# Performance work log

Hardware: AMD Instinct MI355X
Metric: run time of the kernel (lower is better)

## Reference

```python
"""Hybrid parallel-branch decoder block (1 layer).

Residual stream x: (BATCH, SEQ, D_MODEL) float32; positions: (BATCH, SEQ) int32.
Layer:  h = RMSNorm(x)
        z = h @ W_in  -> [pool channels | q | k | v | gate_pool | gate_attn]
        a = multi-scale causal pooling mixer (4 groups, windows 2/4/8/16, pool - x,
            per-group linear map, per-channel scale)            -> D_MODEL wide
        b = sliding-window GQA (window 128, QK-norm, partial rotary, learned sinks)
                                                                -> D_MODEL wide
        x = x + W_out (sigmoid(gate_pool) * a + sigmoid(gate_attn) * b)
        x = x + ConvGLU-FFN(RMSNorm(x))   (up-proj -> causal depthwise conv w=3 -> SiLU gate -> down)
Output: (BATCH, SEQ, D_MODEL).
"""
import jax, jax.numpy as jnp
from jax import lax

D_MODEL = 1024
BATCH = 8
SEQ = 4096
DEPTH = 1

POOL_WINDOWS = (2, 4, 8, 16)
N_POOL_GROUPS = len(POOL_WINDOWS)
POOL_WIDTH = D_MODEL
POOL_GROUP = POOL_WIDTH // N_POOL_GROUPS
HEAD_DIM = 64
N_Q_HEADS = D_MODEL // HEAD_DIM
N_KV_HEADS = 2
GQA_GROUP = N_Q_HEADS // N_KV_HEADS
WINDOW = 128
BLOCK = 128
ROPE_DIM = HEAD_DIM // 4
ROPE_THETA = 500000.0
Q_WIDTH = N_Q_HEADS * HEAD_DIM
KV_WIDTH = N_KV_HEADS * HEAD_DIM
D_FF = 2816
CONV_WIDTH = 3
EPS = 1e-6
IN_WIDTH = POOL_WIDTH + Q_WIDTH + 2 * KV_WIDTH + 2 * D_MODEL


def rmsnorm(x, g):
    xf = x.astype(jnp.float32)
    r = lax.rsqrt(jnp.mean(xf * xf, axis=-1, keepdims=True) + EPS)
    return (xf * r * g.astype(jnp.float32)).astype(x.dtype)


def partial_rope(x, positions):
    half = ROPE_DIM // 2
    inv_freq = ROPE_THETA ** (-jnp.arange(0, ROPE_DIM, 2, dtype=jnp.float32) / ROPE_DIM)
    ang = positions.astype(jnp.float32)[..., None] * inv_freq
    cos = jnp.cos(ang)[:, :, None, :]
    sin = jnp.sin(ang)[:, :, None, :]
    xf = x.astype(jnp.float32)
    x1, x2, xp = xf[..., :half], xf[..., half:ROPE_DIM], xf[..., ROPE_DIM:]
    out = jnp.concatenate([x1 * cos - x2 * sin, x2 * cos + x1 * sin, xp], axis=-1)
    return out.astype(x.dtype)


def pool_mixer(u, w_pool, pool_scale):
    B, S, _ = u.shape
    ug = u.reshape(B, S, N_POOL_GROUPS, POOL_GROUP).astype(jnp.float32)
    cs = jnp.cumsum(ug, axis=1)
    t = jnp.arange(S, dtype=jnp.float32)
    pooled = []
    for g, w in enumerate(POOL_WINDOWS):
        csg = cs[:, :, g]
        shifted = jnp.pad(csg, ((0, 0), (w, 0), (0, 0)))[:, :S]
        count = jnp.minimum(t + 1.0, float(w))[None, :, None]
        pooled.append((csg - shifted) / count)
    pooled = jnp.stack(pooled, axis=2) - ug
    mixed = jnp.einsum('bsgc,gcd->bsgd', pooled.astype(u.dtype), w_pool)
    return mixed.reshape(B, S, POOL_WIDTH) * pool_scale


def swa_sink_attention(q, k, v, sinks):
    B, S = q.shape[0], q.shape[1]
    nb = S // BLOCK
    qb = q.reshape(B, nb, BLOCK, N_KV_HEADS, GQA_GROUP, HEAD_DIM)

    def band(t):
        tb = t.reshape(B, nb, BLOCK, N_KV_HEADS, HEAD_DIM)
        prev = jnp.pad(tb, ((0, 0), (1, 0), (0, 0), (0, 0), (0, 0)))[:, :-1]
        return jnp.concatenate([prev, tb], axis=2)

    kb, vb = band(k), band(v)
    s = jnp.einsum('bnqhgd,bnkhd->bhgnqk', qb, kb,
                   preferred_element_type=jnp.float32)
    q_pos = jnp.arange(BLOCK)[:, None] + BLOCK
    k_pos = jnp.arange(2 * BLOCK)[None, :]
    rel_ok = (k_pos <= q_pos) & (q_pos - k_pos < WINDOW)
    blk_ok = (jnp.arange(nb)[:, None, None] > 0) | (k_pos[None] >= BLOCK)
    mask = rel_ok[None] & blk_ok
    s = jnp.where(mask, s, -jnp.inf)
    sink = sinks.astype(jnp.float32).reshape(1, N_KV_HEADS, GQA_GROUP, 1, 1, 1)
    m = jnp.maximum(jnp.max(s, axis=-1, keepdims=True), sink)
    p = jnp.exp(s - m)
    denom = jnp.sum(p, axis=-1, keepdims=True) + jnp.exp(sink - m)
    probs = (p / denom).astype(v.dtype)
    out = jnp.einsum('bhgnqk,bnkhd->bnqhgd', probs, vb)
    return out.reshape(B, S, Q_WIDTH)


def causal_depthwise_conv(u, w, b):
    S = u.shape[1]
    up = jnp.pad(u, ((0, 0), (CONV_WIDTH - 1, 0), (0, 0)))
    y = b
    for j in range(CONV_WIDTH):
        y = y + w[j] * up[:, j:j + S]
    return y


def setup_inputs(seed: int = 0) -> dict:
    key = jax.random.key(seed)
    ks = jax.random.split(key, 18)
    f32 = jnp.float32
    nrm = lambda k, shape, s: jax.random.normal(k, shape, f32) * s
    x = jax.random.normal(ks[0], (BATCH, SEQ, D_MODEL), f32)
    offsets = jax.random.randint(ks[1], (BATCH, 1), 0, 1024, dtype=jnp.int32)
    positions = offsets + jnp.arange(SEQ, dtype=jnp.int32)[None, :]
    return {
        "x": x,
        "positions": positions,
        "attn_norm": 1.0 + nrm(ks[2], (DEPTH, D_MODEL), 0.05),
        "w_in": nrm(ks[3], (DEPTH, D_MODEL, IN_WIDTH), D_MODEL ** -0.5),
        "b_gate": nrm(ks[4], (DEPTH, 2 * D_MODEL), 0.1),
        "w_pool": nrm(ks[5], (DEPTH, N_POOL_GROUPS, POOL_GROUP, POOL_GROUP), POOL_GROUP ** -0.5),
        "pool_scale": 1.0 + nrm(ks[6], (DEPTH, POOL_WIDTH), 0.1),
        "q_norm": 1.0 + nrm(ks[7], (DEPTH, HEAD_DIM), 0.05),
        "k_norm": 1.0 + nrm(ks[8], (DEPTH, HEAD_DIM), 0.05),
        "sinks": nrm(ks[9], (DEPTH, N_Q_HEADS), 0.5),
        "w_out": nrm(ks[10], (DEPTH, D_MODEL, D_MODEL), D_MODEL ** -0.5),
        "ffn_norm": 1.0 + nrm(ks[11], (DEPTH, D_MODEL), 0.05),
        "w_up": nrm(ks[12], (DEPTH, D_MODEL, 2 * D_FF), D_MODEL ** -0.5),
        "conv_w": nrm(ks[13], (DEPTH, CONV_WIDTH, 2 * D_FF), CONV_WIDTH ** -0.5),
        "conv_b": nrm(ks[14], (DEPTH, 2 * D_FF), 0.02),
        "w_down": nrm(ks[15], (DEPTH, D_FF, D_MODEL), D_FF ** -0.5),
    }


def reference(x, positions, attn_norm, w_in, b_gate, w_pool, pool_scale, q_norm, k_norm,
              sinks, w_out, ffn_norm, w_up, conv_w, conv_b, w_down):
    B, S, _ = x.shape
    scale = HEAD_DIM ** -0.5
    for l in range(DEPTH):
        h = rmsnorm(x, attn_norm[l])
        z = h @ w_in[l]
        o1 = POOL_WIDTH
        o2 = o1 + Q_WIDTH
        o3 = o2 + KV_WIDTH
        o4 = o3 + KV_WIDTH
        u_pool = z[..., :o1]
        q = z[..., o1:o2].reshape(B, S, N_Q_HEADS, HEAD_DIM)
        k = z[..., o2:o3].reshape(B, S, N_KV_HEADS, HEAD_DIM)
        v = z[..., o3:o4].reshape(B, S, N_KV_HEADS, HEAD_DIM)
        gates = jax.nn.sigmoid((z[..., o4:] + b_gate[l]).astype(jnp.float32)).astype(x.dtype)
        g_pool, g_attn = gates[..., :D_MODEL], gates[..., D_MODEL:]

        a = pool_mixer(u_pool, w_pool[l], pool_scale[l])

        q = partial_rope(rmsnorm(q, q_norm[l]), positions) * scale
        k = partial_rope(rmsnorm(k, k_norm[l]), positions)
        b = swa_sink_attention(q, k, v, sinks[l])

        x = x + (g_pool * a + g_attn * b) @ w_out[l]

        h = rmsnorm(x, ffn_norm[l])
        up = causal_depthwise_conv(h @ w_up[l], conv_w[l], conv_b[l])
        gate, val = up[..., :D_FF], up[..., D_FF:]
        x = x + (jax.nn.silu(gate) * val) @ w_down[l]
    return x
```

## Files before the change

### kernel.hip

```cpp
#include <hip/hip_runtime.h>
#include <cstdio>
#include <cstdint>
#include <cmath>

#ifndef MK_N_LAUNCHES
#define MK_N_LAUNCHES 1
#endif

constexpr int DM = 1024, NBATCH = 8, SEQ = 4096, M = NBATCH * SEQ;
constexpr int NIN = 4352, DFF = 2816, NUP = 2 * DFF;
constexpr int ZQ = 1024, ZK = 2048, ZV = 2176, ZG = 2304;
constexpr float EPS = 1e-6f, LOG2E = 1.4426950408889634f;

#define GAS __attribute__((address_space(1)))
#define LAS __attribute__((address_space(3)))
typedef unsigned short bf16_t;
typedef unsigned v4u __attribute__((ext_vector_type(4)));
typedef float f32x4 __attribute__((ext_vector_type(4)));
typedef short bf16x8 __attribute__((ext_vector_type(8)));
typedef GAS unsigned gu32;
#define RLX_AGENT __ATOMIC_RELAXED, __HIP_MEMORY_SCOPE_AGENT
#define LDS_WAIT() asm volatile("s_waitcnt lgkmcnt(0)" ::: "memory")
#define VM_WAIT() asm volatile("s_waitcnt vmcnt(0)" ::: "memory")

__device__ __forceinline__ unsigned f2bf(float f) { unsigned u = __builtin_bit_cast(unsigned, f); return (u + 0x7fffu + ((u >> 16) & 1u)) >> 16; }
typedef float f32x2_t __attribute__((ext_vector_type(2))); typedef __bf16 bf16x2_t __attribute__((ext_vector_type(2)));
__device__ __forceinline__ unsigned pk2(float lo, float hi) { f32x2_t v = {lo, hi}; bf16x2_t b = __builtin_convertvector(v, bf16x2_t); return __builtin_bit_cast(unsigned, b); }
__device__ __forceinline__ float bflo(unsigned w) { return __uint_as_float(w << 16); }
__device__ __forceinline__ float bfhi(unsigned w) { return __uint_as_float(w & 0xffff0000u); }
__device__ __forceinline__ void unpack8(const v4u w, float (&f)[8]) { f[0] = bflo(w.x); f[1] = bfhi(w.x); f[2] = bflo(w.y); f[3] = bfhi(w.y); f[4] = bflo(w.z); f[5] = bfhi(w.z); f[6] = bflo(w.w); f[7] = bfhi(w.w); }
__device__ __forceinline__ v4u pack8(const float (&f)[8]) { v4u w; w.x = pk2(f[0], f[1]); w.y = pk2(f[2], f[3]); w.z = pk2(f[4], f[5]); w.w = pk2(f[6], f[7]); return w; }
__device__ __forceinline__ float sigmoidf_(float x) { return __builtin_amdgcn_rcpf(1.f + __builtin_amdgcn_exp2f(-x * LOG2E)); }

namespace pg8 {
constexpr int BM = 256, BK = 64, HALF = 128, HTB = HALF * BK * 2, STAGE_BYTES = 8 * HTB, NXCD = 8, WGM = 8;
__host__ __device__ __forceinline__ int lds_byte(int r, int c) { const int st = (r >> 4) * 2 + (c >> 5), rr = r & 15, cc = c & 31, ob = rr * 64 + cc * 2; return st * 1024 + (ob ^ (((ob >> 9) & 1) << 5)); }
__host__ __device__ __forceinline__ void stage_rc(int b, int& R, int& C) { const int st = b / 1024, sb = b % 1024, swz = sb ^ (((sb >> 9) & 1) << 5); R = (st >> 1) * 16 + swz / 64; C = (st & 1) * 32 + (swz % 64) / 2; }
__host__ __device__ __forceinline__ int perm32(int rho) { const int n = rho >> 4, i = rho & 15; return 8 * (i >> 2) + 4 * n + (i & 3); }

struct Unit { const char* a; const char* b; int pm, pn; };
struct Gemm { int lda, ldb, K; size_t hstepA, hstepB; };

struct TileOrder {
    int nM, nN, nwg, G, c; const char* A; const char* B; size_t sA, sB, sApn;
    __device__ void init(int nM_, int nN_, int G_, int c_, const void* A_, const void* B_, size_t sA_, size_t sB_, size_t sApn_) { nM = nM_; nN = nN_; nwg = nM * nN; G = G_; c = c_; A = (const char*)A_; B = (const char*)B_; sA = sA_; sB = sB_; sApn = sApn_; }
    __device__ bool next(int i, Unit& u) const {
        const long L = (long)i * G + c; if (L >= nwg) return false;
        int wgid = (int)L; { const int q = nwg / NXCD, r = nwg % NXCD, xcd = wgid % NXCD, off = wgid / NXCD; wgid = (xcd < r ? xcd * (q + 1) : r * (q + 1) + (xcd - r) * q) + off; }
        const int nig = WGM * nN, gid = wgid / nig, fm = gid * WGM, gsz = (nM - fm) < WGM ? (nM - fm) : WGM;
        u.pm = fm + ((wgid % nig) % gsz); u.pn = (wgid % nig) / gsz;
        u.a = A + (size_t)u.pm * sA + (size_t)u.pn * sApn; u.b = B + (size_t)u.pn * sB; return true;
    }
};

template <int BMODE> __device__ __forceinline__ int mapB(int R) { return BMODE == 1 ? ((R & ~31) + perm32(R & 31)) : (BMODE == 2 ? (64 * (R >> 5) + perm32(R & 31)) : R); }
template <int AMODE> __device__ __forceinline__ int mapA(int R) { return AMODE == 1 ? (128 * (R >> 6) + 8 * (R & 15) + ((R >> 4) & 3)) : R; }

template <class Epi, class Sched, bool ALIGN_EPI>
__device__ __forceinline__ void gemm_phase(LAS unsigned char* lds, const Gemm g, const Sched& S, const Epi& E) {
    const int tid = threadIdx.x, wid = __builtin_amdgcn_readfirstlane(tid >> 6), lane = tid & 63, wr = wid >> 2, wc = wid & 3, fr = lane & 15, fq = lane >> 4;
    const int nt = g.K / BK;
    unsigned voffA[2], voffB[2];
#pragma unroll
    for (int i = 0; i < 2; ++i) { int R, C; stage_rc(tid * 16 + i * 8192, R, C); const int Rb = mapB<Epi::BMODE>(R);
        voffA[i] = (unsigned)(mapA<Epi::AMODE>(R) * g.lda + C) * 2u; voffB[i] = (unsigned)(Rb * g.ldb + C) * 2u; }
    const size_t kstep = (size_t)(BK * 2);
    const size_t hstepA = g.hstepA, hstepB = g.hstepB;
    const unsigned ldsw = (unsigned)wid * 1024u;
    const int aoff = lds_byte(wr * 64 + fr, fq * 8), boff = lds_byte(wc * 32 + fr, fq * 8);
#define PG8_SA(b, h) (((b) * 2 + (h)) * HTB)
#define PG8_SB(b, h) ((4 + (b) * 2 + (h)) * HTB)
#define PG8_STAGE(bufoff, gbase, voff) do { _Pragma("unroll") for (int _i = 0; _i < 2; ++_i) \
        __builtin_amdgcn_global_load_lds((const unsigned*)((const char*)(gbase) + (voff)[_i]), (LAS unsigned*)(lds + (bufoff) + ldsw + _i * 8192), 16, 0, 0); } while (0)
#define PG8_LDA(dst, b, h) do { _Pragma("unroll") for (int m = 0; m < 4; ++m) _Pragma("unroll") for (int k = 0; k < 2; ++k) dst[m][k] = *(const LAS bf16x8*)(lds + PG8_SA(b, h) + aoff + m * 2048 + k * 1024); } while (0)
#define PG8_LDB(dst, b, h) do { _Pragma("unroll") for (int n = 0; n < 2; ++n) _Pragma("unroll") for (int k = 0; k < 2; ++k) dst[n][k] = *(const LAS bf16x8*)(lds + PG8_SB(b, h) + boff + n * 2048 + k * 1024); } while (0)
#define PG8_MMA(ai, bj, At, Bt) do { __builtin_amdgcn_s_setprio(1); _Pragma("unroll") for (int m = 0; m < 4; ++m) _Pragma("unroll") for (int n = 0; n < 2; ++n) _Pragma("unroll") for (int k = 0; k < 2; ++k) \
        acc[ai][bj][m][n] = __builtin_amdgcn_mfma_f32_16x16x32_bf16(Bt[n][k], At[m][k], acc[ai][bj][m][n], 0, 0, 0); __builtin_amdgcn_s_setprio(0); } while (0)
#define PG8_WAIT_V(n) asm volatile("s_waitcnt vmcnt(" #n ")" ::: "memory")
#define PG8_WAIT_L(n) asm volatile("s_waitcnt lgkmcnt(" #n ")" ::: "memory")
#define PG8_BAR __builtin_amdgcn_s_barrier()
#define PG8_SCHED __builtin_amdgcn_sched_barrier(0)
    Unit cur, nxt; int ui = 0;
    if (!S.next(0, cur)) return;
    f32x4 acc[2][2][4][2];
#pragma unroll
    for (int a = 0; a < 2; ++a)
#pragma unroll
        for (int b = 0; b < 2; ++b)
#pragma unroll
            for (int m = 0; m < 4; ++m)
#pragma unroll
                for (int n = 0; n < 2; ++n) acc[a][b][m][n] = (f32x4){0.f, 0.f, 0.f, 0.f};
    bf16x8 At[4][2], B0[2][2], B1[2][2];
    const char* cA = cur.a; const char* cB = cur.b;
    PG8_STAGE(PG8_SB(0, 0), cB, voffB); PG8_STAGE(PG8_SB(0, 1), cB + hstepB, voffB); PG8_STAGE(PG8_SA(0, 0), cA, voffA); PG8_STAGE(PG8_SA(0, 1), cA + hstepA, voffA);
    if (wr == 1) PG8_BAR;
    PG8_WAIT_V(2); PG8_BAR;
    PG8_STAGE(PG8_SB(1, 0), cB + kstep, voffB); PG8_STAGE(PG8_SA(1, 0), cA + kstep, voffA); PG8_STAGE(PG8_SB(1, 1), cB + hstepB + kstep, voffB);
    PG8_WAIT_V(6); PG8_BAR;
    for (;;) {
        const bool has_next = S.next(ui + 1, nxt);
        const char* nA = has_next ? nxt.a : cA; const char* nB = has_next ? nxt.b : cB;
        for (int t = 0; t < nt; t += 2) {
            const bool last = (t == nt - 2);
            const char* a1 = cA + (size_t)(t + 1) * kstep;
            const char* a2 = last ? nA : cA + (size_t)(t + 2) * kstep; const char* b2 = last ? nB : cB + (size_t)(t + 2) * kstep;
            const char* a3 = a2 + kstep; const char* b3 = b2 + kstep;
            PG8_LDB(B0, 0, 0); PG8_LDB(B1, 0, 1); PG8_SCHED; PG8_LDA(At, 0, 0); PG8_STAGE(PG8_SA(1, 1), a1 + hstepA, voffA);
            PG8_WAIT_V(8); PG8_WAIT_L(0); PG8_BAR; PG8_MMA(0, 0, At, B0); PG8_MMA(0, 1, At, B1); PG8_BAR; PG8_SCHED;
            PG8_LDA(At, 0, 1); PG8_STAGE(PG8_SB(0, 0), b2, voffB); PG8_STAGE(PG8_SB(0, 1), b2 + hstepB, voffB); PG8_STAGE(PG8_SA(0, 0), a2, voffA);
            PG8_WAIT_V(8); PG8_WAIT_L(0); PG8_BAR; PG8_MMA(1, 0, At, B0); PG8_MMA(1, 1, At, B1); PG8_BAR; PG8_SCHED;
            PG8_LDB(B0, 1, 0); PG8_LDB(B1, 1, 1); PG8_SCHED; PG8_LDA(At, 1, 0); PG8_STAGE(PG8_SA(0, 1), a2 + hstepA, voffA);
            PG8_WAIT_V(8); PG8_WAIT_L(0); PG8_BAR; PG8_MMA(0, 0, At, B0); PG8_MMA(0, 1, At, B1); PG8_BAR; PG8_SCHED;
            PG8_LDA(At, 1, 1); PG8_STAGE(PG8_SB(1, 0), b3, voffB); PG8_STAGE(PG8_SB(1, 1), b3 + hstepB, voffB); PG8_STAGE(PG8_SA(1, 0), a3, voffA);
            PG8_WAIT_V(8); PG8_WAIT_L(0); PG8_BAR; PG8_MMA(1, 0, At, B0); PG8_MMA(1, 1, At, B1); PG8_BAR; PG8_SCHED;
        }
        if constexpr (ALIGN_EPI) { if (wr == 0) PG8_BAR; }
        E(acc, cur, wr, wc, fr, fq);
        if (!has_next) break;
#pragma unroll
        for (int a = 0; a < 2; ++a)
#pragma unroll
            for (int b = 0; b < 2; ++b)
#pragma unroll
                for (int m = 0; m < 4; ++m)
#pragma unroll
                    for (int n = 0; n < 2; ++n) acc[a][b][m][n] = (f32x4){0.f, 0.f, 0.f, 0.f};
        cur = nxt; cA = nA; cB = nB; ++ui;
        if constexpr (ALIGN_EPI) { if (wr == 1) PG8_BAR; }
    }
    PG8_WAIT_V(0);
    if constexpr (!ALIGN_EPI) { if (wr == 0) PG8_BAR; }
    PG8_BAR;
#undef PG8_SA
#undef PG8_SB
#undef PG8_STAGE
#undef PG8_LDA
#undef PG8_LDB
#undef PG8_MMA
#undef PG8_WAIT_V
#undef PG8_WAIT_L
#undef PG8_BAR
#undef PG8_SCHED
}

struct EpiIn {
    static constexpr int BMODE = 2, AMODE = 0;
    const float* r1; const float* qn; const float* kn; const float* bg; bf16_t* U; bf16_t* Q; bf16_t* Kb; bf16_t* Vb; bf16_t* G; const float* TAB; int fl;
    __device__ __forceinline__ void operator()(const f32x4 (&acc)[2][2][4][2], const Unit& u, int wr, int wc, int fr, int fq) const {
        if (fl & 2) return;
        const int row0 = u.pm * BM + wr * 64 + fr, hc = wc * 64 + 8 * fq, pn = u.pn;
        int mode, ld, coloff; bf16_t* base; const float* par = nullptr; float qs = 1.f; bool rope = false;
        if (pn < 4) { mode = 0; base = U; ld = DM; coloff = pn * 256 + hc; }
        else if (pn < 8) { mode = 1; base = Q; ld = DM; coloff = (pn - 4) * 256 + hc; par = qn + 8 * fq; qs = 0.125f * LOG2E; }
        else if (pn == 8) { if (wc < 2) { mode = 1; base = Kb; ld = 128; coloff = hc; par = kn + 8 * fq; rope = true; } else { mode = 0; base = Vb; ld = 128; coloff = hc - 128; } }
        else { mode = 2; base = G; ld = 2 * DM; coloff = (pn - 9) * 256 + hc; par = bg + coloff; }
        float rs[8];
#pragma unroll
        for (int e = 0; e < 8; ++e) rs[e] = r1[row0 + (e >> 2) * HALF + (e & 3) * 16];
        f32x4 pv[2][2];
#pragma unroll
        for (int bj = 0; bj < 2; ++bj)
#pragma unroll
            for (int n = 0; n < 2; ++n) pv[bj][n] = par ? *(const f32x4*)(par + 32 * bj + 4 * n) : (f32x4){0.f, 0.f, 0.f, 0.f};
        asm volatile("" : "+v"(rs[0]), "+v"(rs[1]), "+v"(rs[2]), "+v"(rs[3]), "+v"(rs[4]), "+v"(rs[5]), "+v"(rs[6]), "+v"(rs[7]));
        asm volatile("" : "+v"(pv[0][0]), "+v"(pv[0][1]), "+v"(pv[1][0]), "+v"(pv[1][1]));
#pragma unroll
        for (int e = 0; e < 8; ++e) { const int ai = e >> 2, m = e & 3; const int row = row0 + ai * HALF + m * 16;
            f32x4 v[2][2];
#pragma unroll
            for (int bj = 0; bj < 2; ++bj)
#pragma unroll
                for (int n = 0; n < 2; ++n) v[bj][n] = acc[ai][bj][m][n] * rs[e];
            if (mode == 1) { float ss = 0.f;
#pragma unroll
                for (int bj = 0; bj < 2; ++bj)
#pragma unroll
                    for (int n = 0; n < 2; ++n) ss += (v[bj][n][0] * v[bj][n][0] + v[bj][n][1] * v[bj][n][1]) + (v[bj][n][2] * v[bj][n][2] + v[bj][n][3] * v[bj][n][3]);
                ss += __shfl_xor(ss, 16); ss += __shfl_xor(ss, 32);
                const float rr = qs * __builtin_amdgcn_rsqf(ss * (1.f / 64.f) + EPS);
#pragma unroll
                for (int bj = 0; bj < 2; ++bj)
#pragma unroll
                    for (int n = 0; n < 2; ++n) v[bj][n] = v[bj][n] * rr * pv[bj][n];
                if (rope) {
                    f32x4 p0, p1;
#pragma unroll
                    for (int j = 0; j < 4; ++j) { p0[j] = __shfl_xor(v[0][0][j], 16); p1[j] = __shfl_xor(v[0][1][j], 16); }
                    if (fq < 2) { const float* tb = TAB + (size_t)row * 16; const f32x4 c0 = *(const f32x4*)tb, c1 = *(const f32x4*)(tb + 4), s0 = *(const f32x4*)(tb + 8), s1 = *(const f32x4*)(tb + 12);
                        const float sg = fq == 0 ? -1.f : 1.f; v[0][0] = v[0][0] * c0 + sg * (p0 * s0); v[0][1] = v[0][1] * c1 + sg * (p1 * s1); } } }
            else if (mode == 2) {
#pragma unroll
                for (int bj = 0; bj < 2; ++bj)
#pragma unroll
                    for (int n = 0; n < 2; ++n)
#pragma unroll
                        for (int j = 0; j < 4; ++j) v[bj][n][j] = v[bj][n][j] + pv[bj][n][j]; }
            bf16_t* rowp = base + (size_t)row * ld + coloff;
#pragma unroll
            for (int bj = 0; bj < 2; ++bj) { v4u w; w.x = pk2(v[bj][0][0], v[bj][0][1]); w.y = pk2(v[bj][0][2], v[bj][0][3]); w.z = pk2(v[bj][1][0], v[bj][1][1]); w.w = pk2(v[bj][1][2], v[bj][1][3]);
                if (!(fl & 1)) *(v4u*)(rowp + 32 * bj) = w; else asm volatile("" :: "v"(w)); } }
    }
};
struct EpiRes {
    static constexpr int BMODE = 0, AMODE = 0;
    const float* base; float* out; int ldc;
    __device__ __forceinline__ void operator()(const f32x4 (&acc)[2][2][4][2], const Unit& u, int wr, int wc, int fr, int fq) const {
        const int row0 = u.pm * BM + wr * 64 + fr, col0 = u.pn * BM + wc * 32 + 4 * fq;
#pragma unroll
        for (int ai = 0; ai < 2; ++ai) { f32x4 b[4][2][2];
#pragma unroll
            for (int m = 0; m < 4; ++m)
#pragma unroll
                for (int bj = 0; bj < 2; ++bj)
#pragma unroll
                    for (int n = 0; n < 2; ++n) b[m][bj][n] = *(const f32x4*)(base + (size_t)(row0 + ai * HALF + m * 16) * ldc + col0 + bj * HALF + n * 16);
#pragma unroll
            for (int m = 0; m < 4; ++m) asm volatile("" : "+v"(b[m][0][0]), "+v"(b[m][0][1]), "+v"(b[m][1][0]), "+v"(b[m][1][1]));
#pragma unroll
            for (int m = 0; m < 4; ++m)
#pragma unroll
                for (int bj = 0; bj < 2; ++bj)
#pragma unroll
                    for (int n = 0; n < 2; ++n) *(f32x4*)(out + (size_t)(row0 + ai * HALF + m * 16) * ldc + col0 + bj * HALF + n * 16) = b[m][bj][n] + acc[ai][bj][m][n];
            asm volatile("" ::: "memory"); }
    }
};
struct EpiOut2 {
    static constexpr int BMODE = 1, AMODE = 0;
    const bf16_t* base; float* out;
    __device__ __forceinline__ void operator()(const f32x4 (&acc)[2][2][4][2], const Unit& u, int wr, int wc, int fr, int fq) const {
        const int row0 = u.pm * BM + wr * 64 + fr, col0 = u.pn * BM + wc * 32 + 8 * fq;
#pragma unroll
        for (int ai = 0; ai < 2; ++ai) { v4u b[4][2];
#pragma unroll
            for (int m = 0; m < 4; ++m)
#pragma unroll
                for (int bj = 0; bj < 2; ++bj) b[m][bj] = *(const v4u*)(base + (size_t)(row0 + ai * HALF + m * 16) * DM + col0 + bj * HALF);
            asm volatile("" : "+v"(b[0][0]), "+v"(b[0][1]), "+v"(b[1][0]), "+v"(b[1][1]), "+v"(b[2][0]), "+v"(b[2][1]), "+v"(b[3][0]), "+v"(b[3][1]));
#pragma unroll
            for (int m = 0; m < 4; ++m)
#pragma unroll
                for (int bj = 0; bj < 2; ++bj) { float f[8]; unpack8(b[m][bj], f); float* op = out + (size_t)(row0 + ai * HALF + m * 16) * DM + col0 + bj * HALF;
                    const f32x4 a0 = acc[ai][bj][m][0], a1 = acc[ai][bj][m][1];
                    *(f32x4*)op = (f32x4){f[0] + a0[0], f[1] + a0[1], f[2] + a0[2], f[3] + a0[3]}; *(f32x4*)(op + 4) = (f32x4){f[4] + a1[0], f[5] + a1[1], f[6] + a1[2], f[7] + a1[3]}; }
            asm volatile("" ::: "memory"); }
    }
};
struct EpiMix {
    static constexpr int BMODE = 1, AMODE = 0;
    const bf16_t* G; const bf16_t* BO; bf16_t* MIX;
    __device__ __forceinline__ void operator()(const f32x4 (&acc)[2][2][4][2], const Unit& u, int wr, int wc, int fr, int fq) const {
        const int row0 = u.pm * BM + wr * 64 + fr, col0 = u.pn * BM + wc * 32 + 8 * fq;
#pragma unroll
        for (int ai = 0; ai < 2; ++ai)
#pragma unroll
            for (int mh = 0; mh < 2; ++mh) { v4u gp[2][2], ga[2][2], bo[2][2];
#pragma unroll
                for (int mm = 0; mm < 2; ++mm)
#pragma unroll
                    for (int bj = 0; bj < 2; ++bj) { const size_t row = (size_t)(row0 + ai * HALF + (2 * mh + mm) * 16); const int c = col0 + bj * HALF;
                        gp[mm][bj] = *(const v4u*)(G + row * (2 * DM) + c); ga[mm][bj] = *(const v4u*)(G + row * (2 * DM) + DM + c); bo[mm][bj] = *(const v4u*)(BO + row * DM + c); }
                asm volatile("" : "+v"(gp[0][0]), "+v"(gp[0][1]), "+v"(gp[1][0]), "+v"(gp[1][1]), "+v"(ga[0][0]), "+v"(ga[0][1]), "+v"(ga[1][0]), "+v"(ga[1][1]));
                asm volatile("" : "+v"(bo[0][0]), "+v"(bo[0][1]), "+v"(bo[1][0]), "+v"(bo[1][1]));
#pragma unroll
                for (int mm = 0; mm < 2; ++mm)
#pragma unroll
                    for (int bj = 0; bj < 2; ++bj) { const int m = 2 * mh + mm; const size_t row = (size_t)(row0 + ai * HALF + m * 16); const int c = col0 + bj * HALF;
                        float p[8], a[8], b[8], o[8]; unpack8(gp[mm][bj], p); unpack8(ga[mm][bj], a); unpack8(bo[mm][bj], b);
                        const f32x4 a0 = acc[ai][bj][m][0], a1 = acc[ai][bj][m][1];
#pragma unroll
                        for (int j = 0; j < 4; ++j) { o[j] = sigmoidf_(p[j]) * a0[j] + sigmoidf_(a[j]) * b[j]; o[4 + j] = sigmoidf_(p[4 + j]) * a1[j] + sigmoidf_(a[4 + j]) * b[4 + j]; }
                        *(v4u*)(MIX + row * DM + c) = pack8(o); }
                asm volatile("" ::: "memory"); }
    }
};
struct EpiOut1 {
    static constexpr int BMODE = 1, AMODE = 0;
    const float* x; float* out; bf16_t* X1B; float* SSQ;
    __device__ __forceinline__ void operator()(const f32x4 (&acc)[2][2][4][2], const Unit& u, int wr, int wc, int fr, int fq) const {
        const int row0 = u.pm * BM + wr * 64 + fr, col0 = u.pn * BM + wc * 32 + 8 * fq;
#pragma unroll
        for (int ai = 0; ai < 2; ++ai) { f32x4 xv[4][2][2];
#pragma unroll
            for (int m = 0; m < 4; ++m)
#pragma unroll
                for (int bj = 0; bj < 2; ++bj) { const size_t off = (size_t)(row0 + ai * HALF + m * 16) * DM + col0 + bj * HALF; xv[m][bj][0] = *(const f32x4*)(x + off); xv[m][bj][1] = *(const f32x4*)(x + off + 4); }
#pragma unroll
            for (int m = 0; m < 4; ++m) asm volatile("" : "+v"(xv[m][0][0]), "+v"(xv[m][0][1]), "+v"(xv[m][1][0]), "+v"(xv[m][1][1]));
#pragma unroll
            for (int m = 0; m < 4; ++m) { const size_t row = (size_t)(row0 + ai * HALF + m * 16); float ss = 0.f;
#pragma unroll
                for (int bj = 0; bj < 2; ++bj) { const size_t off = row * DM + col0 + bj * HALF;
                    const f32x4 v0 = xv[m][bj][0] + acc[ai][bj][m][0], v1 = xv[m][bj][1] + acc[ai][bj][m][1];
                    ss += (v0[0] * v0[0] + v0[1] * v0[1]) + (v0[2] * v0[2] + v0[3] * v0[3]) + (v1[0] * v1[0] + v1[1] * v1[1]) + (v1[2] * v1[2] + v1[3] * v1[3]);
                    v4u w; w.x = pk2(v0[0], v0[1]); w.y = pk2(v0[2], v0[3]); w.z = pk2(v1[0], v1[1]); w.w = pk2(v1[2], v1[3]);
                    *(v4u*)(X1B + off) = w; }
                ss += __shfl_xor(ss, 16); ss += __shfl_xor(ss, 32);
                if (fq == 0) SSQ[row * 16 + u.pn * 4 + wc] = ss; }
            asm volatile("" ::: "memory"); }
    }
};
__device__ __forceinline__ float dpp_shr1(float v) { return __int_as_float(__builtin_amdgcn_update_dpp(0, __float_as_int(v), 0x111, 0xf, 0xf, true)); }
__device__ __forceinline__ f32x4 dpp_shr1(f32x4 v) { f32x4 r; r[0] = dpp_shr1(v[0]); r[1] = dpp_shr1(v[1]); r[2] = dpp_shr1(v[2]); r[3] = dpp_shr1(v[3]); return r; }
struct EpiConv {
    static constexpr int BMODE = 1, AMODE = 1;
    const float* ssq; const float* cw; const float* cb; bf16_t* HACT; float* Y01; float* HALO; int fl;
    __device__ __forceinline__ void operator()(f32x4 (&acc)[2][2][4][2], const Unit& u, int wr, int wc, int fr, int fq) const {
        if (fl & 2) return;
#define AE(e, bj, n) acc[(e) >> 2][bj][(e) & 3][n]
        const int trow0 = u.pm * BM + 128 * wr + 8 * fr, q = u.pm * 2 + wr, colg = u.pn * 128 + wc * 32 + 8 * fq;
        f32x4 sp[8], cwv[4][4];
#pragma unroll
        for (int e = 0; e < 8; ++e) sp[e] = *(const f32x4*)(ssq + (size_t)(trow0 + e) * 16 + 4 * fq);
#define LDCW(it) do { const int c = ((it) >> 1) * DFF + colg + 4 * ((it) & 1); cwv[it][0] = *(const f32x4*)(cw + c); cwv[it][1] = *(const f32x4*)(cw + NUP + c); cwv[it][2] = *(const f32x4*)(cw + 2 * NUP + c); cwv[it][3] = *(const f32x4*)(cb + c); } while (0)
        LDCW(0);
        asm volatile("" : "+v"(sp[0]), "+v"(sp[1]), "+v"(sp[2]), "+v"(sp[3]), "+v"(sp[4]), "+v"(sp[5]), "+v"(sp[6]), "+v"(sp[7]));
#pragma unroll
        for (int e = 0; e < 8; ++e) { float t = (sp[e].x + sp[e].y) + (sp[e].z + sp[e].w); t += __shfl_xor(t, 16); t += __shfl_xor(t, 32);
            const float r2 = __builtin_amdgcn_rsqf(t * (1.f / 1024.f) + EPS);
#pragma unroll
            for (int bj = 0; bj < 2; ++bj) { AE(e, bj, 0) *= r2; AE(e, bj, 1) *= r2; }
            asm volatile("" : "+v"(AE(e, 0, 0)), "+v"(AE(e, 0, 1)), "+v"(AE(e, 1, 0)), "+v"(AE(e, 1, 1))); }
        if (fr == 15) {
#pragma unroll
            for (int e = 6; e < 8; ++e)
#pragma unroll
                for (int bj = 0; bj < 2; ++bj) { float* hp = HALO + ((size_t)(q * 2 + (e - 6)) * NUP + bj * DFF + colg); *(f32x4*)hp = AE(e, bj, 0); *(f32x4*)(hp + 4) = AE(e, bj, 1); } }
#pragma unroll
        for (int it = 0; it < 4; ++it) { const int bj = it >> 1, n = it & 1;
            asm volatile("" ::: "memory");
            if (it < 3) LDCW(it + 1);
            asm volatile("" : "+v"(cwv[it][0]), "+v"(cwv[it][1]), "+v"(cwv[it][2]), "+v"(cwv[it][3]));
            const f32x4 w0 = cwv[it][0], w1 = cwv[it][1], w2 = cwv[it][2], bb = cwv[it][3];
            const f32x4 p6 = dpp_shr1(AE(6, bj, n)), p7 = dpp_shr1(AE(7, bj, n));
#pragma unroll
            for (int e = 7; e >= 2; --e) AE(e, bj, n) = w2 * AE(e, bj, n) + (w1 * AE(e - 1, bj, n) + (w0 * AE(e - 2, bj, n) + bb));
            AE(1, bj, n) = w2 * AE(1, bj, n) + (w1 * AE(0, bj, n) + (w0 * p7 + bb));
            AE(0, bj, n) = w2 * AE(0, bj, n) + (w1 * p7 + (w0 * p6 + bb));
            asm volatile("" : "+v"(AE(0, bj, n)), "+v"(AE(1, bj, n)), "+v"(AE(2, bj, n)), "+v"(AE(3, bj, n)), "+v"(AE(4, bj, n)), "+v"(AE(5, bj, n)), "+v"(AE(6, bj, n)), "+v"(AE(7, bj, n))); }
#undef LDCW
        if (fr == 0) {
#pragma unroll
            for (int e = 0; e < 2; ++e)
#pragma unroll
                for (int bj = 0; bj < 2; ++bj) { float* yp = Y01 + ((size_t)(q * 2 + e) * NUP + bj * DFF + colg); *(f32x4*)yp = AE(e, bj, 0); *(f32x4*)(yp + 4) = AE(e, bj, 1); } }
#pragma unroll
        for (int e = 0; e < 8; ++e) { const f32x4 g0 = AE(e, 0, 0), g1 = AE(e, 0, 1), v0 = AE(e, 1, 0), v1 = AE(e, 1, 1); float o[8];
#pragma unroll
            for (int j = 0; j < 4; ++j) { o[j] = g0[j] * sigmoidf_(g0[j]) * v0[j]; o[4 + j] = g1[j] * sigmoidf_(g1[j]) * v1[j]; }
            const v4u pw = pack8(o); if (!(fl & 1)) *(v4u*)(HACT + (size_t)(trow0 + e) * DFF + colg) = pw; else asm volatile("" :: "v"(pw)); asm volatile("" ::: "memory"); }
#undef AE
    }
};
}

constexpr int NWAVES = 8, NTHR = NWAVES * 64;
constexpr int N_PHASES = 13;
constexpr size_t MiB = 1u << 20;
constexpr size_t WS_CTL = 0, CTL_ZERO_BYTES = 1 * MiB;
constexpr size_t WS_R1 = 1 * MiB;
constexpr size_t WS_SSQ = 498 * MiB;
constexpr size_t WS_TAB = 2 * MiB;
constexpr size_t WS_WIN = 4 * MiB, WS_WP = 13 * MiB, WS_WO = 14 * MiB, WS_WU = 16 * MiB, WS_WD = 28 * MiB;
constexpr size_t WS_XB = 34 * MiB;
constexpr size_t WS_Z = 98 * MiB;
constexpr size_t WS_Y01 = WS_Z, WS_HALO = WS_Z + 16 * MiB, WS_HACT = WS_Z + 176 * MiB;
constexpr size_t WS_B = 370 * MiB;
constexpr size_t WS_AP = 434 * MiB;
constexpr size_t WS_END = 500 * MiB;
static_assert(WS_WIN + (size_t)NIN * DM * 2 <= WS_WP && WS_WU + (size_t)NUP * DM * 2 <= WS_WD && WS_WD + (size_t)DM * DFF * 2 <= WS_XB, "weights map");
static_assert(WS_Z + (size_t)M * NIN * 2 <= WS_B && WS_HACT + (size_t)M * DFF * 2 <= WS_SSQ && WS_AP + (size_t)M * DM * 2 <= WS_SSQ, "activation map");
constexpr int CW_BAR = 4096;
constexpr int RING_BYTES = 131072, LDSCTL_OFF = RING_BYTES, MISC_OFF = LDSCTL_OFF + 320, LDS_BYTES = 147456;

#define XB_TMO      128
#define XB_XCNT(j)  (256  + 64 * (j))
#define XB_XSUB(j)  (1280 + 64 * (j))
#define XB_XGEN(j)  (2304 + 64 * (j))
#define XB_TOP      3328
#define XB_TOPGEN   3392
#define XCD_BAR_WORDS 3456
#define XB_SPIN_CAP (1u << 18)
__device__ __forceinline__ unsigned xb_ld(unsigned* p)              { return __hip_atomic_load(p, __ATOMIC_RELAXED, __HIP_MEMORY_SCOPE_AGENT); }
__device__ __forceinline__ unsigned xb_add(unsigned* p, unsigned v) { return __hip_atomic_fetch_add(p, v, __ATOMIC_RELAXED, __HIP_MEMORY_SCOPE_AGENT); }
__device__ __forceinline__ unsigned xb_xcc_id() { return (unsigned)__builtin_amdgcn_s_getreg((3 << 11) | 20) & 0xFu; }
#define XB_SPIN(cond, bar) do { unsigned _sp = 0; while (cond) { __builtin_amdgcn_s_sleep(1); \
    if ((++_sp & 255u) == 0u) { if (xb_ld(&(bar)[XB_TMO])) break; if (_sp > XB_SPIN_CAP) { atomicAdd(&(bar)[XB_TMO], 1u); break; } } } } while (0)
struct XcdBarrier { unsigned* bar; unsigned x; volatile LAS unsigned* st; };
__device__ __forceinline__ XcdBarrier xcd_barrier_post(unsigned* bar, volatile LAS unsigned* st) {
    XcdBarrier b; b.bar = bar; b.x = xb_xcc_id(); b.st = st;
    if (threadIdx.x == 0) (void)xb_add(&bar[XB_XCNT(b.x)], 1u);
    return b;
}
__device__ __forceinline__ void xcd_barrier_complete(unsigned* bar, unsigned x, unsigned& nloc, unsigned& nx) {
    const unsigned G = gridDim.x * gridDim.y * gridDim.z;
    unsigned sum, cnt, mine, sp = 0u;
    for (;;) {
        sum = 0u; cnt = 0u; mine = 0u;
#pragma unroll
        for (unsigned j = 0; j < 16; ++j) { const unsigned c = xb_ld(&bar[XB_XCNT(j)]); sum += c; cnt += (c > 0u) ? 1u : 0u; mine = (j == x) ? c : mine; }
        if (sum == G) break;
        __builtin_amdgcn_s_sleep(1);
        if ((++sp & 255u) == 0u) { if (xb_ld(&bar[XB_TMO])) break; if (sp > XB_SPIN_CAP) { atomicAdd(&bar[XB_TMO], 1u); break; } }
    }
    nloc = mine > 0u ? mine : 1u; nx = cnt > 0u ? cnt : 1u;
}
__device__ __forceinline__ void xcd_barrier(const XcdBarrier& b) {
    asm volatile("s_waitcnt vmcnt(0)" ::: "memory");
    __syncthreads();
    if (threadIdx.x == 0) {
        unsigned* bar = b.bar;
        __builtin_amdgcn_s_waitcnt(0);
        unsigned nloc = b.st[0], nx = b.st[1];
        if (nloc == 0u) { xcd_barrier_complete(bar, b.x, nloc, nx); b.st[0] = nloc; b.st[1] = nx; }
        const unsigned old = xb_add(&bar[XB_XSUB(b.x)], 1u);
        const unsigned gen = old / nloc;
        if (old + 1u == (gen + 1u) * nloc) {
            __builtin_amdgcn_fence(__ATOMIC_RELEASE, "agent");
            asm volatile("s_waitcnt vmcnt(0)" ::: "memory");
            const unsigned og = xb_add(&bar[XB_TOP], 1u);
            const unsigned tg = og / nx;
            if (og + 1u == (tg + 1u) * nx) xb_add(&bar[XB_TOPGEN], 1u);
            else XB_SPIN(xb_ld(&bar[XB_TOPGEN]) == tg, bar);
            __builtin_amdgcn_fence(__ATOMIC_ACQUIRE, "agent");
            xb_add(&bar[XB_XGEN(b.x)], 1u);
            asm volatile("s_waitcnt vmcnt(0)" ::: "memory");
        } else {
            XB_SPIN(xb_ld(&bar[XB_XGEN(b.x)]) == gen, bar);
            __builtin_amdgcn_fence(__ATOMIC_ACQUIRE, "agent");
            asm volatile("s_waitcnt vmcnt(0)" ::: "memory");
        }
    }
    __syncthreads();
}

struct Frame {
    LAS unsigned char* lds; volatile LAS unsigned* MISC; gu32* ctl;
    int tid, lane, wave, vcu, G;
};
__device__ __forceinline__ float wave_sum(float v) {
#pragma unroll
    for (int o = 1; o < 64; o <<= 1) v += __shfl_xor(v, o);
    return v;
}

__device__ __forceinline__ void p0_transpose_item(const float* W, int K, int N, bf16_t* WT, const float* kscale, const float* nscale, LAS float* scr, int item, int lane) {
    const int nblk = N / 32, kb = item / nblk, nb = item % nblk, k0 = 64 * kb, n0 = 32 * nb;
    const float ns = nscale ? nscale[n0 + (lane & 31)] : 1.f;
    float wv[32];
#pragma unroll
    for (int i = 0; i < 32; ++i) wv[i] = W[(size_t)(k0 + 2 * i + (lane >> 5)) * N + n0 + (lane & 31)];
#pragma unroll
    for (int i = 0; i < 32; i += 8) asm volatile("" : "+v"(wv[i]), "+v"(wv[i + 1]), "+v"(wv[i + 2]), "+v"(wv[i + 3]), "+v"(wv[i + 4]), "+v"(wv[i + 5]), "+v"(wv[i + 6]), "+v"(wv[i + 7]));
#pragma unroll
    for (int i = 0; i < 32; ++i) { const int kk = 2 * i + (lane >> 5); const float ks = kscale ? kscale[k0 + kk] : 1.f; scr[kk * 33 + (lane & 31)] = wv[i] * ks * ns; }
    LDS_WAIT(); asm volatile("" ::: "memory");
    const int c = lane & 7;
#pragma unroll
    for (int j = 0; j < 4; ++j) { const int n = (lane >> 3) + 8 * j; const LAS float* s = scr + (8 * c) * 33 + n;
        v4u o; o.x = pk2(s[0 * 33], s[1 * 33]); o.y = pk2(s[2 * 33], s[3 * 33]); o.z = pk2(s[4 * 33], s[5 * 33]); o.w = pk2(s[6 * 33], s[7 * 33]);
        *(GAS v4u*)(WT + (size_t)(n0 + n) * K + k0 + 8 * c) = o; }
    LDS_WAIT(); asm volatile("" ::: "memory");
}
__device__ __forceinline__ void row_bf16_rs(int lane, const float* xrow, bf16_t* orow, float* rs) {
    const GAS f32x4* xr = (const GAS f32x4*)xrow + lane;
    f32x4 v[4]; float s = 0.f;
#pragma unroll
    for (int j = 0; j < 4; ++j) { v[j] = xr[64 * j]; s += (v[j].x * v[j].x + v[j].y * v[j].y) + (v[j].z * v[j].z + v[j].w * v[j].w); }
    s = wave_sum(s);
    if (lane == 0) *rs = __builtin_amdgcn_rsqf(s * (1.f / DM) + EPS);
    GAS unsigned long long* o8 = (GAS unsigned long long*)orow + lane;
#pragma unroll
    for (int j = 0; j < 4; ++j) o8[64 * j] = (unsigned long long)pk2(v[j].x, v[j].y) | ((unsigned long long)pk2(v[j].z, v[j].w) << 32);
}

typedef float f32x16 __attribute__((ext_vector_type(16)));
typedef short s16x4 __attribute__((ext_vector_type(4)));
constexpr int AT_KP = 72, AT_VP = 260;
constexpr int AT_K_OFF = 0, AT_V_OFF = 256 * AT_KP * 2, AT_W_OFF = 71680, AT_W_BYTES = 4608;
static_assert(AT_V_OFF + 64 * AT_VP * 2 <= AT_W_OFF && AT_W_OFF + 8 * AT_W_BYTES <= RING_BYTES, "attention LDS map");
__device__ __forceinline__ int crow16(int r, int hi) { return (r & 3) + 8 * (r >> 2) + 4 * hi; }
__device__ __forceinline__ void attn_chunk(int c, int nblk, int lane, bf16x8 q0, bf16x8 q1, bf16x8 q2, bf16x8 q3, f32x4 t0, f32x4 t1, f32x4 t2, f32x4 t3, float sinkv,
                                           const LAS bf16_t* Ks, const LAS bf16_t* Vt, LAS bf16_t* stg, LAS float* wsf, bf16_t* orow  ) {
    const int r32 = lane & 31, hi = lane >> 5; const float NEG = -INFINITY;
    {
        const v4u w = __builtin_bit_cast(v4u, q0); v4u pr; pr.x = __shfl_xor(w.x, 32); pr.y = __shfl_xor(w.y, 32); pr.z = __shfl_xor(w.z, 32); pr.w = __shfl_xor(w.w, 32);
        float a[8], p[8], o[8]; unpack8(w, a); unpack8(pr, p); const float sg = hi == 0 ? -1.f : 1.f;
#pragma unroll
        for (int j = 0; j < 4; ++j) { o[j] = a[j] * t0[j] + sg * p[j] * t2[j]; o[4 + j] = a[4 + j] * t1[j] + sg * p[4 + j] * t3[j]; }
        q0 = __builtin_bit_cast(bf16x8, pack8(o)); }
    f32x16 S[5];
#pragma unroll
    for (int t = 0; t < 5; ++t) {
#pragma unroll
        for (int r = 0; r < 16; ++r) S[t][r] = 0.f;
        const LAS bf16_t* kp = Ks + ((c + t) * 32 + r32) * AT_KP + 8 * hi;
        S[t] = __builtin_amdgcn_mfma_f32_32x32x16_bf16(*(const LAS bf16x8*)(kp), q0, S[t], 0, 0, 0);
        S[t] = __builtin_amdgcn_mfma_f32_32x32x16_bf16(*(const LAS bf16x8*)(kp + 16), q1, S[t], 0, 0, 0);
        S[t] = __builtin_amdgcn_mfma_f32_32x32x16_bf16(*(const LAS bf16x8*)(kp + 32), q2, S[t], 0, 0, 0);
        S[t] = __builtin_amdgcn_mfma_f32_32x32x16_bf16(*(const LAS bf16x8*)(kp + 48), q3, S[t], 0, 0, 0);
    }
#pragma unroll
    for (int r = 0; r < 16; ++r) { const int jj = crow16(r, hi); if (!(jj > r32)) S[0][r] = NEG; if (!(jj <= r32)) S[4][r] = NEG; }
#pragma unroll
    for (int t = 0; t < 5; ++t) { if (nblk == 0 && c + t < 4) {
#pragma unroll
        for (int r = 0; r < 16; ++r) S[t][r] = NEG; } }
    float mx = NEG;
#pragma unroll
    for (int t = 0; t < 5; ++t)
#pragma unroll
        for (int r = 0; r < 16; ++r) mx = fmaxf(mx, S[t][r]);
    mx = fmaxf(mx, __shfl_xor(mx, 32)); mx = fmaxf(mx, sinkv);
    float l = 0.f;
#pragma unroll
    for (int t = 0; t < 5; ++t)
#pragma unroll
        for (int r = 0; r < 16; ++r) { const float p = __builtin_amdgcn_exp2f(S[t][r] - mx); S[t][r] = p; l += p; }
    l += __shfl_xor(l, 32); l += __builtin_amdgcn_exp2f(sinkv - mx);
    f32x16 O[2];
#pragma unroll
    for (int r = 0; r < 16; ++r) { O[0][r] = 0.f; O[1][r] = 0.f; }
#pragma unroll
    for (int t = 0; t < 5; ++t)
#pragma unroll
        for (int s = 0; s < 2; ++s) {
            v4u pw; pw.x = pk2(S[t][8 * s + 0], S[t][8 * s + 1]); pw.y = pk2(S[t][8 * s + 2], S[t][8 * s + 3]); pw.z = pk2(S[t][8 * s + 4], S[t][8 * s + 5]); pw.w = pk2(S[t][8 * s + 6], S[t][8 * s + 7]);
            const bf16x8 xs = __builtin_bit_cast(bf16x8, pw);
#pragma unroll
            for (int d0 = 0; d0 < 2; ++d0) { const LAS bf16_t* vp = Vt + (32 * d0 + r32) * AT_VP + (c + t) * 32 + 16 * s + 4 * hi;
                const s16x4 lo = *(const LAS s16x4*)vp, hh = *(const LAS s16x4*)(vp + 8);
                const bf16x8 vf = __builtin_shufflevector(lo, hh, 0, 1, 2, 3, 4, 5, 6, 7);
                O[d0] = __builtin_amdgcn_mfma_f32_32x32x16_bf16(xs, vf, O[d0], 0, 0, 0); }
        }
    asm volatile("s_waitcnt lgkmcnt(0)" ::: "memory");
    if (hi == 0) wsf[r32] = 1.f / l;
    asm volatile("s_waitcnt lgkmcnt(0)" ::: "memory");
#pragma unroll
    for (int r = 0; r < 16; ++r) { const int qi = crow16(r, hi); const float inv = wsf[qi];
        stg[qi * 64 + r32] = (bf16_t)f2bf(O[0][r] * inv); stg[qi * 64 + 32 + r32] = (bf16_t)f2bf(O[1][r] * inv); }
    asm volatile("s_waitcnt lgkmcnt(0)" ::: "memory");
#pragma unroll
    for (int i = 0; i < 4; ++i) { const int row = i * 8 + (lane >> 3), ch = lane & 7; const v4u v = *(const LAS v4u*)(stg + row * 64 + ch * 8);
        *(v4u*)(orow + (size_t)row * DM + 8 * ch) = v; }
    asm volatile("s_waitcnt lgkmcnt(0)" ::: "memory");
}
__device__ __forceinline__ void attn_phase(Frame& F, const bf16_t* Q, int ldq, const bf16_t* K, int ldk, const bf16_t* V, int ldv, const float* TAB, const float* sinks, bf16_t* BO) {
    LAS bf16_t* Ks = (LAS bf16_t*)(F.lds + AT_K_OFF); LAS bf16_t* Vt = (LAS bf16_t*)(F.lds + AT_V_OFF);
    LAS bf16_t* stg = (LAS bf16_t*)(F.lds + AT_W_OFF + F.wave * AT_W_BYTES); LAS float* wsf = (LAS float*)(F.lds + AT_W_OFF + F.wave * AT_W_BYTES + 4096);
    const int lane = F.lane, r32 = lane & 31, hi = lane >> 5;
    constexpr int NU = NBATCH * 32 * 2;
    v4u kvr[4], vvr[4];
#define AT_LOAD_KV(un) do { const int kvh_ = (un) & 1, b_ = (un) >> 6; const long row0_ = (long)b_ * SEQ + (long)(((un) >> 1) & 31) * 128; \
        _Pragma("unroll") for (int i = 0; i < 4; ++i) { const int c_ = F.tid + i * NTHR, r_ = c_ >> 3, ch_ = c_ & 7; const long grow_ = row0_ - 128 + r_; kvr[i] = (v4u){0u, 0u, 0u, 0u}; vvr[i] = (v4u){0u, 0u, 0u, 0u}; \
            if (grow_ >= (long)b_ * SEQ) { kvr[i] = *(const v4u*)(K + (size_t)grow_ * ldk + 64 * kvh_ + 8 * ch_); vvr[i] = *(const v4u*)(V + (size_t)grow_ * ldv + 64 * kvh_ + 8 * ch_); } } } while (0)
#define AT_LOAD_Q(c, qq, tt) do { const size_t qrow_ = (size_t)(row0 + 32 * (c) + r32); const bf16_t* qp_ = Q + qrow_ * ldq + 64 * head + 8 * hi; const float* tb_ = TAB + qrow_ * 16; \
        qq[0] = *(const bf16x8*)qp_; qq[1] = *(const bf16x8*)(qp_ + 16); qq[2] = *(const bf16x8*)(qp_ + 32); qq[3] = *(const bf16x8*)(qp_ + 48); \
        tt[0] = *(const f32x4*)tb_; tt[1] = *(const f32x4*)(tb_ + 4); tt[2] = *(const f32x4*)(tb_ + 8); tt[3] = *(const f32x4*)(tb_ + 12); } while (0)
    int unit = F.vcu;
    if (unit < NU) AT_LOAD_KV(unit);
    while (unit < NU) {
        const int kvh = unit & 1, nblk = (unit >> 1) & 31, b = unit >> 6;
        const long row0 = (long)b * SEQ + (long)nblk * 128;
        const int head = kvh * 8 + F.wave;
        const float sinkv = sinks[head] * LOG2E;
        bf16x8 qa[4], qb[4]; f32x4 ta[4], tb[4];
        AT_LOAD_Q(0, qa, ta);
        __syncthreads();
#pragma unroll
        for (int i = 0; i < 4; ++i) { const int c = F.tid + i * NTHR, r = c >> 3, ch = c & 7;
            *(LAS v4u*)(Ks + r * AT_KP + 8 * ch) = kvr[i];
            LAS bf16_t* vp = Vt + (8 * ch) * AT_VP + r; const v4u vv = vvr[i];
            vp[0 * AT_VP] = (bf16_t)(vv.x & 0xffffu); vp[1 * AT_VP] = (bf16_t)(vv.x >> 16); vp[2 * AT_VP] = (bf16_t)(vv.y & 0xffffu); vp[3 * AT_VP] = (bf16_t)(vv.y >> 16);
            vp[4 * AT_VP] = (bf16_t)(vv.z & 0xffffu); vp[5 * AT_VP] = (bf16_t)(vv.z >> 16); vp[6 * AT_VP] = (bf16_t)(vv.w & 0xffffu); vp[7 * AT_VP] = (bf16_t)(vv.w >> 16); }
        __syncthreads();
        const int next = unit + F.G;
        if (next < NU) AT_LOAD_KV(next);
        bf16_t* ob = BO + (size_t)row0 * DM + 64 * head;
        AT_LOAD_Q(1, qb, tb); attn_chunk(0, nblk, lane, qa[0], qa[1], qa[2], qa[3], ta[0], ta[1], ta[2], ta[3], sinkv, Ks, Vt, stg, wsf, ob);
        AT_LOAD_Q(2, qa, ta); attn_chunk(1, nblk, lane, qb[0], qb[1], qb[2], qb[3], tb[0], tb[1], tb[2], tb[3], sinkv, Ks, Vt, stg, wsf, ob + (size_t)32 * DM);
        AT_LOAD_Q(3, qb, tb); attn_chunk(2, nblk, lane, qa[0], qa[1], qa[2], qa[3], ta[0], ta[1], ta[2], ta[3], sinkv, Ks, Vt, stg, wsf, ob + (size_t)64 * DM);
        attn_chunk(3, nblk, lane, qb[0], qb[1], qb[2], qb[3], tb[0], tb[1], tb[2], tb[3], sinkv, Ks, Vt, stg, wsf, ob + (size_t)96 * DM);
        unit = next;
    }
#undef AT_LOAD_KV
#undef AT_LOAD_Q
    __syncthreads();
}

template <int G_> __device__ __forceinline__ void pool_prep_item(const bf16_t* U, bf16_t* P, int tb, int ch) {
    constexpr int W = 2 << G_, NR = 8 + W - 1;
    const int t0 = tb * 8, ts0 = t0 & (SEQ - 1);
    v4u rows[NR];
#pragma unroll
    for (int k = 0; k < NR; ++k) { const int tseq = ts0 - (W - 1) + k; rows[k] = (v4u){0u, 0u, 0u, 0u}; if (tseq >= 0) rows[k] = *(const v4u*)(U + (size_t)(t0 - (W - 1) + k) * DM + 8 * ch); }
    float s[8];
#pragma unroll
    for (int j = 0; j < 8; ++j) s[j] = 0.f;
#pragma unroll
    for (int k = 0; k < W; ++k) { float f[8]; unpack8(rows[k], f);
#pragma unroll
        for (int j = 0; j < 8; ++j) s[j] += f[j]; }
#pragma unroll
    for (int t = 0; t < 8; ++t) { float u[8]; unpack8(rows[t + W - 1], u);
        if (t > 0) { float o[8]; unpack8(rows[t - 1], o);
#pragma unroll
            for (int j = 0; j < 8; ++j) s[j] += u[j] - o[j]; }
        const int cnt = (ts0 + t + 1 < W) ? ts0 + t + 1 : W; const float ic = 1.f / (float)cnt; float r[8];
#pragma unroll
        for (int j = 0; j < 8; ++j) r[j] = s[j] * ic - u[j];
        *(v4u*)(P + (size_t)(t0 + t) * DM + 8 * ch) = pack8(r); }
}

__device__ __forceinline__ void rows4_bf16_rs(int lane, const float* xrow, bf16_t* orow, float* rs) {
    f32x4 v[4][4];
#pragma unroll
    for (int r = 0; r < 4; ++r)
#pragma unroll
        for (int j = 0; j < 4; ++j) v[r][j] = *((const GAS f32x4*)(xrow + (size_t)r * DM) + lane + 64 * j);
#pragma unroll
    for (int r = 0; r < 4; ++r) asm volatile("" : "+v"(v[r][0]), "+v"(v[r][1]), "+v"(v[r][2]), "+v"(v[r][3]));
#pragma unroll
    for (int r = 0; r < 4; ++r) { float s = 0.f;
#pragma unroll
        for (int j = 0; j < 4; ++j) s += (v[r][j].x * v[r][j].x + v[r][j].y * v[r][j].y) + (v[r][j].z * v[r][j].z + v[r][j].w * v[r][j].w);
        s = wave_sum(s);
        if (lane == 0) rs[r] = __builtin_amdgcn_rsqf(s * (1.f / DM) + EPS);
        GAS unsigned long long* o8 = (GAS unsigned long long*)(orow + (size_t)r * DM) + lane;
#pragma unroll
        for (int j = 0; j < 4; ++j) o8[64 * j] = (unsigned long long)pk2(v[r][j].x, v[r][j].y) | ((unsigned long long)pk2(v[r][j].z, v[r][j].w) << 32); }
}

struct Args { const void* in[16]; float* out; unsigned char* ws; double invf[8]; int ph_lo, ph_hi, li, flags; };

__global__ void __launch_bounds__(NTHR, 2) mega_fwd(Args args) {
    extern __shared__ __attribute__((aligned(16))) unsigned char lds[];
    Frame F;
    F.lds = (LAS unsigned char*)lds;
    F.MISC = (volatile LAS unsigned*)(F.lds + MISC_OFF);
    F.tid = threadIdx.x; F.lane = F.tid & 63; F.wave = __builtin_amdgcn_readfirstlane(F.tid >> 6);
    F.G = gridDim.x; { const int bx = blockIdx.x; F.vcu = (F.G % 8 == 0) ? (bx % 8) * (F.G / 8) + bx / 8 : bx; }
    unsigned char* ws = args.ws;
    F.ctl = (gu32*)(ws + WS_CTL);
    const float* x = (const float*)args.in[0]; const int* positions = (const int*)args.in[1]; const float* attn_norm = (const float*)args.in[2];
    const float* w_in = (const float*)args.in[3]; const float* b_gate = (const float*)args.in[4]; const float* w_pool = (const float*)args.in[5];
    const float* pool_scale = (const float*)args.in[6]; const float* q_norm = (const float*)args.in[7]; const float* k_norm = (const float*)args.in[8];
    const float* sinks = (const float*)args.in[9]; const float* w_out = (const float*)args.in[10]; const float* ffn_norm = (const float*)args.in[11];
    const float* w_up = (const float*)args.in[12]; const float* conv_w = (const float*)args.in[13]; const float* conv_b = (const float*)args.in[14];
    const float* w_down = (const float*)args.in[15];
    float* out = args.out;
    float* R1 = (float*)(ws + WS_R1); float* SSQ = (float*)(ws + WS_SSQ); float* TAB = (float*)(ws + WS_TAB);
    bf16_t* Win_t = (bf16_t*)(ws + WS_WIN); bf16_t* Wp_t = (bf16_t*)(ws + WS_WP); bf16_t* Wo_t = (bf16_t*)(ws + WS_WO); bf16_t* Wu_t = (bf16_t*)(ws + WS_WU); bf16_t* Wd_t = (bf16_t*)(ws + WS_WD);
    bf16_t* XB = (bf16_t*)(ws + WS_XB); bf16_t* U = (bf16_t*)(ws + WS_Z); bf16_t* QB = (bf16_t*)(ws + WS_Z + 64 * MiB); bf16_t* KB = (bf16_t*)(ws + WS_Z + 128 * MiB); bf16_t* VB = (bf16_t*)(ws + WS_Z + 136 * MiB); bf16_t* GB = (bf16_t*)(ws + WS_Z + 144 * MiB); float* Y01 = (float*)(ws + WS_Y01); float* HALO = (float*)(ws + WS_HALO); bf16_t* HACT = (bf16_t*)(ws + WS_HACT);
    bf16_t* BO = (bf16_t*)(ws + WS_B); bf16_t* AP = (bf16_t*)(ws + WS_AP);

    for (int u = F.tid; u < (LDS_BYTES - LDSCTL_OFF) / 4; u += NTHR) ((LAS unsigned*)(F.lds + LDSCTL_OFF))[u] = 0u;
    __syncthreads();
    XcdBarrier bar; bar.bar = (unsigned*)(F.ctl + CW_BAR) + args.li * XCD_BAR_WORDS; bar.x = 0; bar.st = nullptr;
    if (MK_N_LAUNCHES == 1) bar = xcd_barrier_post((unsigned*)(F.ctl + CW_BAR) + args.li * XCD_BAR_WORDS, F.MISC + 8);
#define GRID_BAR() do { if (MK_N_LAUNCHES == 1) xcd_barrier(bar); } while (0)
    const int lo = args.ph_lo, hi = args.ph_hi;
#define IN(k) (lo <= (k) && (k) < hi)
#define BOTH(k) (IN(k) && IN((k) + 1))
    const int gt = F.vcu * NTHR + F.tid, GT = F.G * NTHR;
    const int gw = F.vcu * NWAVES + F.wave, NGW = F.G * NWAVES;

    if (IN(0)) {
        LAS float* scr = (LAS float*)(F.lds + F.wave * 16384);
        constexpr int I_IN = (DM / 64) * (NIN / 32), I_P = (256 / 64) * (256 / 32), I_O = (DM / 64) * (DM / 32), I_U = (DM / 64) * (NUP / 32), I_D = (DFF / 64) * (DM / 32);
        constexpr int NITEMS = I_IN + 4 * I_P + I_O + I_U + I_D;
        for (int it = gw; it < NITEMS; it += NGW) {
            int r = it;
            if (r < I_IN) { p0_transpose_item(w_in, DM, NIN, Win_t, attn_norm, nullptr, scr, r, F.lane); continue; } r -= I_IN;
            if (r < 4 * I_P) { const int g = r / I_P; p0_transpose_item(w_pool + (size_t)g * 65536, 256, 256, Wp_t + (size_t)g * 65536, nullptr, pool_scale + 256 * g, scr, r % I_P, F.lane); continue; } r -= 4 * I_P;
            if (r < I_O) { p0_transpose_item(w_out, DM, DM, Wo_t, nullptr, nullptr, scr, r, F.lane); continue; } r -= I_O;
            if (r < I_U) { p0_transpose_item(w_up, DM, NUP, Wu_t, ffn_norm, nullptr, scr, r, F.lane); continue; } r -= I_U;
            p0_transpose_item(w_down, DFF, DM, Wd_t, nullptr, nullptr, scr, r, F.lane);
        }
        for (int m = 4 * gw; m < M; m += 4 * NGW) rows4_bf16_rs(F.lane, x + (size_t)m * DM, XB + (size_t)m * DM, R1 + m);
        for (int idx = gt; idx < M * 8; idx += GT) { const int m = idx >> 3, j = idx & 7;
            double rev = (double)positions[m] * args.invf[j]; rev -= floor(rev); const float fr = (float)rev;
            TAB[(size_t)m * 16 + j] = __builtin_amdgcn_cosf(fr); TAB[(size_t)m * 16 + 8 + j] = __builtin_amdgcn_sinf(fr); }
        if (BOTH(0)) GRID_BAR();
    }
    if (IN(1)) {
        pg8::Gemm g{DM, DM, DM, (size_t)128 * DM * 2, (size_t)32 * DM * 2};
        pg8::TileOrder S; S.init(M / 256, NIN / 256, F.G, (int)blockIdx.x, XB, Win_t, (size_t)256 * DM * 2, (size_t)256 * DM * 2, 0);
        pg8::EpiIn E{R1, q_norm, k_norm, b_gate, U, QB, KB, VB, GB, TAB, args.flags};
        pg8::gemm_phase<pg8::EpiIn, pg8::TileOrder, true>(F.lds, g, S, E);
        if (BOTH(1)) GRID_BAR();
    }
    if (IN(2)) {
        bf16_t* P = XB;
        for (int wi = gw; wi < 8192; wi += NGW) { const int g = wi >> 11, tb = 2 * (wi & 2047) + (F.lane >> 5), ch = 32 * g + (F.lane & 31);
            if (g == 0) pool_prep_item<0>(U, P, tb, ch); else if (g == 1) pool_prep_item<1>(U, P, tb, ch); else if (g == 2) pool_prep_item<2>(U, P, tb, ch); else pool_prep_item<3>(U, P, tb, ch); }
        if (!(args.flags & 4)) attn_phase(F, QB, DM, KB, 128, VB, 128, TAB, sinks, BO);
        if (BOTH(2)) GRID_BAR();
    }
    if (IN(4)) {
        pg8::Gemm g{DM, 256, 256, (size_t)128 * DM * 2, (size_t)128 * 256 * 2};
        pg8::TileOrder S; S.init(M / 256, 4, F.G, (int)blockIdx.x, XB, Wp_t, (size_t)256 * DM * 2, (size_t)256 * 256 * 2, (size_t)256 * 2);
        pg8::EpiMix E{GB, BO, AP};
        pg8::gemm_phase<pg8::EpiMix, pg8::TileOrder, true>(F.lds, g, S, E);
        if (BOTH(4)) GRID_BAR();
    }
    if (IN(6)) {
        pg8::Gemm g{DM, DM, DM, (size_t)128 * DM * 2, (size_t)128 * DM * 2};
        pg8::TileOrder S; S.init(M / 256, DM / 256, F.G, (int)blockIdx.x, AP, Wo_t, (size_t)256 * DM * 2, (size_t)256 * DM * 2, 0);
        pg8::EpiOut1 E{x, out, XB, SSQ};
        pg8::gemm_phase<pg8::EpiOut1, pg8::TileOrder, true>(F.lds, g, S, E);
        if (BOTH(6)) GRID_BAR();
    }
    if (IN(8)) {
        pg8::Gemm g{DM, DM, DM, (size_t)4 * DM * 2, (size_t)DFF * DM * 2};
        pg8::TileOrder S; S.init(M / 256, DFF / 128, F.G, (int)blockIdx.x, XB, Wu_t, (size_t)256 * DM * 2, (size_t)128 * DM * 2, 0);
        pg8::EpiConv E{SSQ, conv_w, conv_b, HACT, Y01, HALO, args.flags};
        pg8::gemm_phase<pg8::EpiConv, pg8::TileOrder, true>(F.lds, g, S, E);
        if (BOTH(8)) GRID_BAR();
    }
    if (IN(12)) {
        pg8::Gemm g{DFF, DFF, DFF, (size_t)128 * DFF * 2, (size_t)128 * DFF * 2};
        pg8::TileOrder S; S.init(M / 256, DM / 256, F.G, (int)blockIdx.x, HACT, Wd_t, (size_t)256 * DFF * 2, (size_t)256 * DFF * 2, 0);
        { pg8::Unit fu;
          for (int ui = 0; S.next(ui, fu); ++ui)
            for (int idx = F.tid; idx < 2 * (DFF / 8); idx += NTHR) { const int q = fu.pm * 2 + idx / (DFF / 8), c8 = idx % (DFF / 8);
                if ((q & 31) == 0) continue;
                float y0[16], y1[16];
#pragma unroll
                for (int h = 0; h < 2; ++h)
#pragma unroll
                    for (int v = 0; v < 2; ++v) { const int c = h * DFF + 8 * c8 + 4 * v;
                        const f32x4 a0 = *(const f32x4*)(Y01 + (size_t)(q * 2 + 0) * NUP + c), a1 = *(const f32x4*)(Y01 + (size_t)(q * 2 + 1) * NUP + c);
                        const f32x4 h6 = *(const f32x4*)(HALO + (size_t)((q - 1) * 2 + 0) * NUP + c), h7 = *(const f32x4*)(HALO + (size_t)((q - 1) * 2 + 1) * NUP + c);
                        const f32x4 w0 = *(const f32x4*)(conv_w + c), w1 = *(const f32x4*)(conv_w + NUP + c);
                        const f32x4 r0 = a0 + w1 * h7 + w0 * h6, r1 = a1 + w0 * h7;
#pragma unroll
                        for (int j = 0; j < 4; ++j) { y0[8 * h + 4 * v + j] = r0[j]; y1[8 * h + 4 * v + j] = r1[j]; } }
                float o0[8], o1[8];
#pragma unroll
                for (int j = 0; j < 8; ++j) { o0[j] = y0[j] * sigmoidf_(y0[j]) * y0[8 + j]; o1[j] = y1[j] * sigmoidf_(y1[j]) * y1[8 + j]; }
                *(v4u*)(HACT + (size_t)(q * 128 + 0) * DFF + 8 * c8) = pack8(o0); *(v4u*)(HACT + (size_t)(q * 128 + 1) * DFF + 8 * c8) = pack8(o1); }
          VM_WAIT(); __syncthreads(); }
        pg8::EpiOut2 E{XB, out};
        pg8::gemm_phase<pg8::EpiOut2, pg8::TileOrder, true>(F.lds, g, S, E);
    }
#undef IN
#undef BOTH
}

extern "C" void kernel_launch(void* const* d_in, const int* in_sizes, int n_in, void* d_out, int out_size, void* d_ws, size_t ws_size, hipStream_t stream) {
    static int grid = 0;
    if (grid == 0) {
        if (n_in != 16 || in_sizes[0] != M * DM || out_size != M * DM || ws_size < WS_END) { fprintf(stderr, "kernel_launch: unexpected shapes (n_in %d, in0 %d, out %d, ws %zu); nothing launched\n", n_in, n_in > 0 ? in_sizes[0] : -1, out_size, ws_size); grid = -1; return; }
        int dev = 0, cus = 0, per_cu = 0;
        if (hipGetDevice(&dev) != hipSuccess || hipDeviceGetAttribute(&cus, hipDeviceAttributeMultiprocessorCount, dev) != hipSuccess) { grid = -1; return; }
        if (hipFuncSetAttribute((const void*)mega_fwd, hipFuncAttributeMaxDynamicSharedMemorySize, LDS_BYTES) != hipSuccess) { fprintf(stderr, "kernel_launch: hipFuncSetAttribute failed\n"); grid = -1; return; }
        if (hipOccupancyMaxActiveBlocksPerMultiprocessor(&per_cu, (const void*)mega_fwd, NTHR, LDS_BYTES) != hipSuccess || per_cu < 1) { fprintf(stderr, "kernel_launch: occupancy query reports %d blocks per CU\n", per_cu); (void)hipGetLastError(); grid = -1; return; }
        grid = cus;
    }
    if (grid < 0) return;
    if (hipMemsetAsync((char*)d_ws + WS_CTL, 0, CTL_ZERO_BYTES, stream) != hipSuccess) return;
    Args a{};
    for (int i = 0; i < 16; ++i) a.in[i] = d_in[i];
    a.out = (float*)d_out; a.ws = (unsigned char*)d_ws;
    for (int j = 0; j < 8; ++j) a.invf[j] = std::pow(500000.0, -(double)j / 8.0) / 6.283185307179586476925;
#ifdef PROBE_PH
#define PROBE_AFTER 1
#endif
#ifdef PROBE_HI
    a.ph_lo = 0; a.ph_hi = PROBE_HI; a.li = 1; hipLaunchKernelGGL(mega_fwd, dim3(grid), dim3(NTHR), LDS_BYTES, stream, a);
#endif
    if (MK_N_LAUNCHES == 1) { a.ph_lo = 0; a.ph_hi = N_PHASES; a.li = 0; hipLaunchKernelGGL(mega_fwd, dim3(grid), dim3(NTHR), LDS_BYTES, stream, a);
#ifdef PROBE_AFTER
        a.ph_lo = PROBE_PH; a.ph_hi = PROBE_PH + 1; a.li = 1; a.flags = PROBE_FL; hipLaunchKernelGGL(mega_fwd, dim3(grid), dim3(NTHR), LDS_BYTES, stream, a);
#endif
    }
    else for (int p = 0; p < N_PHASES; ++p) { a.ph_lo = p; a.ph_hi = p + 1; a.li = p; hipLaunchKernelGGL(mega_fwd, dim3(grid), dim3(NTHR), LDS_BYTES, stream, a); }
}
```

Baseline: 1.083 ms.

## Fuse pool-prep, attention and pool GEMM per CU; prefetch epilogue params

Several changes land together. Pool prep, attention and the pool-mixer GEMM are merged into one phase with a fixed per-CU assignment (PairOrder), which drops a grid barrier between them. Row-scale (RMS) factors are precomputed into an LDS table before the input and up-projection GEMMs, and epilogue parameters for the next tile are prefetched during the current epilogue. Most weight transposes move out of phase 0 into the slack CUs of the input-GEMM phase. Epilogue outputs use nontemporal stores, and the grid is hard-wired to 256 CUs, so the kernel now refuses to launch on devices with fewer.

```diff
diff --git a/kernel.hip b/kernel.hip
--- a/kernel.hip
+++ b/kernel.hip
@@ -38,9 +38,13 @@
 __host__ __device__ __forceinline__ void stage_rc(int b, int& R, int& C) { const int st = b / 1024, sb = b % 1024, swz = sb ^ (((sb >> 9) & 1) << 5); R = (st >> 1) * 16 + swz / 64; C = (st & 1) * 32 + (swz % 64) / 2; }
 __host__ __device__ __forceinline__ int perm32(int rho) { const int n = rho >> 4, i = rho & 15; return 8 * (i >> 2) + 4 * n + (i & 3); }
 
-struct Unit { const char* a; const char* b; int pm, pn; };
+struct Unit { const char* a; const char* b; int pm, pn, idx; };
 struct Gemm { int lda, ldb, K; size_t hstepA, hstepB; };
 
+struct PairOrder {
+    int pm, g0; const char* A; const char* B;
+    __device__ bool next(int i, Unit& u) const { if (i >= 2) return false; u.pm = pm; u.pn = g0 + i; u.idx = i; u.a = A + (size_t)pm * 256 * DM * 2 + (size_t)(g0 + i) * 512; u.b = B + (size_t)(g0 + i) * 65536 * 2; return true; }
+};
 struct TileOrder {
     int nM, nN, nwg, G, c; const char* A; const char* B; size_t sA, sB, sApn;
     __device__ void init(int nM_, int nN_, int G_, int c_, const void* A_, const void* B_, size_t sA_, size_t sB_, size_t sApn_) { nM = nM_; nN = nN_; nwg = nM * nN; G = G_; c = c_; A = (const char*)A_; B = (const char*)B_; sA = sA_; sB = sB_; sApn = sApn_; }
@@ -48,7 +52,7 @@
         const long L = (long)i * G + c; if (L >= nwg) return false;
         int wgid = (int)L; { const int q = nwg / NXCD, r = nwg % NXCD, xcd = wgid % NXCD, off = wgid / NXCD; wgid = (xcd < r ? xcd * (q + 1) : r * (q + 1) + (xcd - r) * q) + off; }
         const int nig = WGM * nN, gid = wgid / nig, fm = gid * WGM, gsz = (nM - fm) < WGM ? (nM - fm) : WGM;
-        u.pm = fm + ((wgid % nig) % gsz); u.pn = (wgid % nig) / gsz;
+        u.pm = fm + ((wgid % nig) % gsz); u.pn = (wgid % nig) / gsz; u.idx = i;
         u.a = A + (size_t)u.pm * sA + (size_t)u.pn * sApn; u.b = B + (size_t)u.pn * sB; return true;
     }
 };
@@ -82,6 +86,8 @@
 #define PG8_SCHED __builtin_amdgcn_sched_barrier(0)
     Unit cur, nxt; int ui = 0;
     if (!S.next(0, cur)) return;
+    typename Epi::State est;
+    E.prefetch(est, cur, wr, wc, fr, fq);
     f32x4 acc[2][2][4][2];
 #pragma unroll
     for (int a = 0; a < 2; ++a)
@@ -116,7 +122,7 @@
             PG8_WAIT_V(8); PG8_WAIT_L(0); PG8_BAR; PG8_MMA(1, 0, At, B0); PG8_MMA(1, 1, At, B1); PG8_BAR; PG8_SCHED;
         }
         if constexpr (ALIGN_EPI) { if (wr == 0) PG8_BAR; }
-        E(acc, cur, wr, wc, fr, fq);
+        E(acc, cur, nxt, has_next, est, wr, wc, fr, fq);
         if (!has_next) break;
 #pragma unroll
         for (int a = 0; a < 2; ++a)
@@ -146,25 +152,33 @@
 
 struct EpiIn {
     static constexpr int BMODE = 2, AMODE = 0;
-    const float* r1; const float* qn; const float* kn; const float* bg; bf16_t* U; bf16_t* Q; bf16_t* Kb; bf16_t* Vb; bf16_t* G; const float* TAB; int fl;
-    __device__ __forceinline__ void operator()(const f32x4 (&acc)[2][2][4][2], const Unit& u, int wr, int wc, int fr, int fq) const {
+    const LAS float* rtab;
+    const float* qn; const float* kn; const float* bg; bf16_t* U; bf16_t* Q; bf16_t* Kb; bf16_t* Vb; bf16_t* G; const float* TAB; int fl;
+    struct State { f32x4 pv[2][2]; };
+    __device__ __forceinline__ const float* par_of(const Unit& u, int wc, int fq) const { const int pn = u.pn, hc = wc * 64 + 8 * fq;
+        if (pn < 4) return nullptr; if (pn < 8) return qn + 8 * fq; if (pn == 8) return wc < 2 ? kn + 8 * fq : nullptr; return bg + (pn - 9) * 256 + hc; }
+    __device__ __forceinline__ void prefetch(State& st, const Unit& u, int wr, int wc, int fr, int fq) const { const float* par = par_of(u, wc, fq);
+#pragma unroll
+        for (int bj = 0; bj < 2; ++bj)
+#pragma unroll
+            for (int n = 0; n < 2; ++n) st.pv[bj][n] = par ? *(const f32x4*)(par + 32 * bj + 4 * n) : (f32x4){0.f, 0.f, 0.f, 0.f}; }
+    __device__ __forceinline__ void operator()(const f32x4 (&acc)[2][2][4][2], const Unit& u, const Unit& nx, bool has_next, State& st, int wr, int wc, int fr, int fq) const {
         if (fl & 2) return;
         const int row0 = u.pm * BM + wr * 64 + fr, hc = wc * 64 + 8 * fq, pn = u.pn;
-        int mode, ld, coloff; bf16_t* base; const float* par = nullptr; float qs = 1.f; bool rope = false;
+        int mode, ld, coloff; bf16_t* base; float qs = 1.f; bool rope = false;
         if (pn < 4) { mode = 0; base = U; ld = DM; coloff = pn * 256 + hc; }
-        else if (pn < 8) { mode = 1; base = Q; ld = DM; coloff = (pn - 4) * 256 + hc; par = qn + 8 * fq; qs = 0.125f * LOG2E; }
-        else if (pn == 8) { if (wc < 2) { mode = 1; base = Kb; ld = 128; coloff = hc; par = kn + 8 * fq; rope = true; } else { mode = 0; base = Vb; ld = 128; coloff = hc - 128; } }
-        else { mode = 2; base = G; ld = 2 * DM; coloff = (pn - 9) * 256 + hc; par = bg + coloff; }
+        else if (pn < 8) { mode = 1; base = Q; ld = DM; coloff = (pn - 4) * 256 + hc; qs = 0.125f * LOG2E; }
+        else if (pn == 8) { if (wc < 2) { mode = 1; base = Kb; ld = 128; coloff = hc; rope = true; } else { mode = 0; base = Vb; ld = 128; coloff = hc - 128; } }
+        else { mode = 2; base = G; ld = 2 * DM; coloff = (pn - 9) * 256 + hc; }
         float rs[8];
 #pragma unroll
-        for (int e = 0; e < 8; ++e) rs[e] = r1[row0 + (e >> 2) * HALF + (e & 3) * 16];
+        for (int e = 0; e < 8; ++e) rs[e] = rtab[u.idx * 256 + wr * 64 + fr + (e >> 2) * HALF + (e & 3) * 16];
         f32x4 pv[2][2];
 #pragma unroll
         for (int bj = 0; bj < 2; ++bj)
 #pragma unroll
-            for (int n = 0; n < 2; ++n) pv[bj][n] = par ? *(const f32x4*)(par + 32 * bj + 4 * n) : (f32x4){0.f, 0.f, 0.f, 0.f};
-        asm volatile("" : "+v"(rs[0]), "+v"(rs[1]), "+v"(rs[2]), "+v"(rs[3]), "+v"(rs[4]), "+v"(rs[5]), "+v"(rs[6]), "+v"(rs[7]));
-        asm volatile("" : "+v"(pv[0][0]), "+v"(pv[0][1]), "+v"(pv[1][0]), "+v"(pv[1][1]));
+            for (int n = 0; n < 2; ++n) pv[bj][n] = st.pv[bj][n];
+        if (has_next) prefetch(st, nx, wr, wc, fr, fq);
 #pragma unroll
         for (int e = 0; e < 8; ++e) { const int ai = e >> 2, m = e & 3; const int row = row0 + ai * HALF + m * 16;
             f32x4 v[2][2];
@@ -193,19 +207,18 @@
 #pragma unroll
                 for (int bj = 0; bj < 2; ++bj)
 #pragma unroll
-                    for (int n = 0; n < 2; ++n)
-#pragma unroll
-                        for (int j = 0; j < 4; ++j) v[bj][n][j] = v[bj][n][j] + pv[bj][n][j]; }
+                    for (int n = 0; n < 2; ++n) v[bj][n] = v[bj][n] + pv[bj][n]; }
             bf16_t* rowp = base + (size_t)row * ld + coloff;
 #pragma unroll
             for (int bj = 0; bj < 2; ++bj) { v4u w; w.x = pk2(v[bj][0][0], v[bj][0][1]); w.y = pk2(v[bj][0][2], v[bj][0][3]); w.z = pk2(v[bj][1][0], v[bj][1][1]); w.w = pk2(v[bj][1][2], v[bj][1][3]);
-                if (!(fl & 1)) *(v4u*)(rowp + 32 * bj) = w; else asm volatile("" :: "v"(w)); } }
+                if (!(fl & 1)) __builtin_nontemporal_store(w, (v4u*)(rowp + 32 * bj)); else asm volatile("" :: "v"(w)); } }
     }
 };
 struct EpiRes {
     static constexpr int BMODE = 0, AMODE = 0;
     const float* base; float* out; int ldc;
-    __device__ __forceinline__ void operator()(const f32x4 (&acc)[2][2][4][2], const Unit& u, int wr, int wc, int fr, int fq) const {
+    struct State {}; __device__ __forceinline__ void prefetch(State&, const Unit&, int, int, int, int) const {}
+    __device__ __forceinline__ void operator()(const f32x4 (&acc)[2][2][4][2], const Unit& u, const Unit&, bool, State&, int wr, int wc, int fr, int fq) const {
         const int row0 = u.pm * BM + wr * 64 + fr, col0 = u.pn * BM + wc * 32 + 4 * fq;
 #pragma unroll
         for (int ai = 0; ai < 2; ++ai) { f32x4 b[4][2][2];
@@ -229,7 +242,8 @@
 struct EpiOut2 {
     static constexpr int BMODE = 1, AMODE = 0;
     const bf16_t* base; float* out;
-    __device__ __forceinline__ void operator()(const f32x4 (&acc)[2][2][4][2], const Unit& u, int wr, int wc, int fr, int fq) const {
+    struct State {}; __device__ __forceinline__ void prefetch(State&, const Unit&, int, int, int, int) const {}
+    __device__ __forceinline__ void operator()(const f32x4 (&acc)[2][2][4][2], const Unit& u, const Unit&, bool, State&, int wr, int wc, int fr, int fq) const {
         const int row0 = u.pm * BM + wr * 64 + fr, col0 = u.pn * BM + wc * 32 + 8 * fq;
 #pragma unroll
         for (int ai = 0; ai < 2; ++ai) { v4u b[4][2];
@@ -250,7 +264,8 @@
 struct EpiMix {
     static constexpr int BMODE = 1, AMODE = 0;
     const bf16_t* G; const bf16_t* BO; bf16_t* MIX;
-    __device__ __forceinline__ void operator()(const f32x4 (&acc)[2][2][4][2], const Unit& u, int wr, int wc, int fr, int fq) const {
+    struct State {}; __device__ __forceinline__ void prefetch(State&, const Unit&, int, int, int, int) const {}
+    __device__ __forceinline__ void operator()(const f32x4 (&acc)[2][2][4][2], const Unit& u, const Unit&, bool, State&, int wr, int wc, int fr, int fq) const {
         const int row0 = u.pm * BM + wr * 64 + fr, col0 = u.pn * BM + wc * 32 + 8 * fq;
 #pragma unroll
         for (int ai = 0; ai < 2; ++ai)
@@ -278,7 +293,8 @@
 struct EpiOut1 {
     static constexpr int BMODE = 1, AMODE = 0;
     const float* x; float* out; bf16_t* X1B; float* SSQ;
-    __device__ __forceinline__ void operator()(const f32x4 (&acc)[2][2][4][2], const Unit& u, int wr, int wc, int fr, int fq) const {
+    struct State {}; __device__ __forceinline__ void prefetch(State&, const Unit&, int, int, int, int) const {}
+    __device__ __forceinline__ void operator()(const f32x4 (&acc)[2][2][4][2], const Unit& u, const Unit&, bool, State&, int wr, int wc, int fr, int fq) const {
         const int row0 = u.pm * BM + wr * 64 + fr, col0 = u.pn * BM + wc * 32 + 8 * fq;
 #pragma unroll
         for (int ai = 0; ai < 2; ++ai) { f32x4 xv[4][2][2];
@@ -305,22 +321,24 @@
 __device__ __forceinline__ f32x4 dpp_shr1(f32x4 v) { f32x4 r; r[0] = dpp_shr1(v[0]); r[1] = dpp_shr1(v[1]); r[2] = dpp_shr1(v[2]); r[3] = dpp_shr1(v[3]); return r; }
 struct EpiConv {
     static constexpr int BMODE = 1, AMODE = 1;
-    const float* ssq; const float* cw; const float* cb; bf16_t* HACT; float* Y01; float* HALO; int fl;
-    __device__ __forceinline__ void operator()(f32x4 (&acc)[2][2][4][2], const Unit& u, int wr, int wc, int fr, int fq) const {
+    const LAS float* rtab;
+    const float* cw; const float* cb; bf16_t* HACT; float* Y01; float* HALO; int fl;
+    struct State { f32x4 c0[4]; };
+    __device__ __forceinline__ void ldcw(f32x4 (&d)[4], int colg, int it) const { const int c = (it >> 1) * DFF + colg + 4 * (it & 1); d[0] = *(const f32x4*)(cw + c); d[1] = *(const f32x4*)(cw + NUP + c); d[2] = *(const f32x4*)(cw + 2 * NUP + c); d[3] = *(const f32x4*)(cb + c); }
+    __device__ __forceinline__ void prefetch(State& st, const Unit& u, int wr, int wc, int fr, int fq) const { ldcw(st.c0, u.pn * 128 + wc * 32 + 8 * fq, 0); }
+    __device__ __forceinline__ void operator()(f32x4 (&acc)[2][2][4][2], const Unit& u, const Unit& nx, bool has_next, State& st, int wr, int wc, int fr, int fq) const {
         if (fl & 2) return;
 #define AE(e, bj, n) acc[(e) >> 2][bj][(e) & 3][n]
         const int trow0 = u.pm * BM + 128 * wr + 8 * fr, q = u.pm * 2 + wr, colg = u.pn * 128 + wc * 32 + 8 * fq;
-        f32x4 sp[8], cwv[4][4];
-#pragma unroll
-        for (int e = 0; e < 8; ++e) sp[e] = *(const f32x4*)(ssq + (size_t)(trow0 + e) * 16 + 4 * fq);
-#define LDCW(it) do { const int c = ((it) >> 1) * DFF + colg + 4 * ((it) & 1); cwv[it][0] = *(const f32x4*)(cw + c); cwv[it][1] = *(const f32x4*)(cw + NUP + c); cwv[it][2] = *(const f32x4*)(cw + 2 * NUP + c); cwv[it][3] = *(const f32x4*)(cb + c); } while (0)
-        LDCW(0);
-        asm volatile("" : "+v"(sp[0]), "+v"(sp[1]), "+v"(sp[2]), "+v"(sp[3]), "+v"(sp[4]), "+v"(sp[5]), "+v"(sp[6]), "+v"(sp[7]));
-#pragma unroll
-        for (int e = 0; e < 8; ++e) { float t = (sp[e].x + sp[e].y) + (sp[e].z + sp[e].w); t += __shfl_xor(t, 16); t += __shfl_xor(t, 32);
-            const float r2 = __builtin_amdgcn_rsqf(t * (1.f / 1024.f) + EPS);
-#pragma unroll
-            for (int bj = 0; bj < 2; ++bj) { AE(e, bj, 0) *= r2; AE(e, bj, 1) *= r2; }
+        f32x4 cwv[4][4];
+#pragma unroll
+        for (int k = 0; k < 4; ++k) cwv[0][k] = st.c0[k];
+        const f32x4 ra = *(const LAS f32x4*)(rtab + u.idx * 256 + 128 * wr + 8 * fr), rb = *(const LAS f32x4*)(rtab + u.idx * 256 + 128 * wr + 8 * fr + 4);
+        const float r2v[8] = {ra[0], ra[1], ra[2], ra[3], rb[0], rb[1], rb[2], rb[3]};
+#pragma unroll
+        for (int e = 0; e < 8; ++e) {
+#pragma unroll
+            for (int bj = 0; bj < 2; ++bj) { AE(e, bj, 0) *= r2v[e]; AE(e, bj, 1) *= r2v[e]; }
             asm volatile("" : "+v"(AE(e, 0, 0)), "+v"(AE(e, 0, 1)), "+v"(AE(e, 1, 0)), "+v"(AE(e, 1, 1))); }
         if (fr == 15) {
 #pragma unroll
@@ -330,7 +348,7 @@
 #pragma unroll
         for (int it = 0; it < 4; ++it) { const int bj = it >> 1, n = it & 1;
             asm volatile("" ::: "memory");
-            if (it < 3) LDCW(it + 1);
+            if (it < 3) ldcw(cwv[it + 1], colg, it + 1);
             asm volatile("" : "+v"(cwv[it][0]), "+v"(cwv[it][1]), "+v"(cwv[it][2]), "+v"(cwv[it][3]));
             const f32x4 w0 = cwv[it][0], w1 = cwv[it][1], w2 = cwv[it][2], bb = cwv[it][3];
             const f32x4 p6 = dpp_shr1(AE(6, bj, n)), p7 = dpp_shr1(AE(7, bj, n));
@@ -339,7 +357,8 @@
             AE(1, bj, n) = w2 * AE(1, bj, n) + (w1 * AE(0, bj, n) + (w0 * p7 + bb));
             AE(0, bj, n) = w2 * AE(0, bj, n) + (w1 * p7 + (w0 * p6 + bb));
             asm volatile("" : "+v"(AE(0, bj, n)), "+v"(AE(1, bj, n)), "+v"(AE(2, bj, n)), "+v"(AE(3, bj, n)), "+v"(AE(4, bj, n)), "+v"(AE(5, bj, n)), "+v"(AE(6, bj, n)), "+v"(AE(7, bj, n))); }
-#undef LDCW
+        asm volatile("" ::: "memory");
+        if (has_next) prefetch(st, nx, wr, wc, fr, fq);
         if (fr == 0) {
 #pragma unroll
             for (int e = 0; e < 2; ++e)
@@ -349,7 +368,7 @@
         for (int e = 0; e < 8; ++e) { const f32x4 g0 = AE(e, 0, 0), g1 = AE(e, 0, 1), v0 = AE(e, 1, 0), v1 = AE(e, 1, 1); float o[8];
 #pragma unroll
             for (int j = 0; j < 4; ++j) { o[j] = g0[j] * sigmoidf_(g0[j]) * v0[j]; o[4 + j] = g1[j] * sigmoidf_(g1[j]) * v1[j]; }
-            const v4u pw = pack8(o); if (!(fl & 1)) *(v4u*)(HACT + (size_t)(trow0 + e) * DFF + colg) = pw; else asm volatile("" :: "v"(pw)); asm volatile("" ::: "memory"); }
+            const v4u pw = pack8(o); if (!(fl & 1)) __builtin_nontemporal_store(pw, (v4u*)(HACT + (size_t)(trow0 + e) * DFF + colg)); else asm volatile("" :: "v"(pw)); asm volatile("" ::: "memory"); }
 #undef AE
     }
 };
@@ -546,11 +565,10 @@
         *(v4u*)(orow + (size_t)row * DM + 8 * ch) = v; }
     asm volatile("s_waitcnt lgkmcnt(0)" ::: "memory");
 }
-__device__ __forceinline__ void attn_phase(Frame& F, const bf16_t* Q, int ldq, const bf16_t* K, int ldk, const bf16_t* V, int ldv, const float* TAB, const float* sinks, bf16_t* BO) {
+__device__ __forceinline__ void attn_phase(Frame& F, int u_first, int u_step, int u_count, const bf16_t* Q, int ldq, const bf16_t* K, int ldk, const bf16_t* V, int ldv, const float* TAB, const float* sinks, bf16_t* BO) {
     LAS bf16_t* Ks = (LAS bf16_t*)(F.lds + AT_K_OFF); LAS bf16_t* Vt = (LAS bf16_t*)(F.lds + AT_V_OFF);
     LAS bf16_t* stg = (LAS bf16_t*)(F.lds + AT_W_OFF + F.wave * AT_W_BYTES); LAS float* wsf = (LAS float*)(F.lds + AT_W_OFF + F.wave * AT_W_BYTES + 4096);
     const int lane = F.lane, r32 = lane & 31, hi = lane >> 5;
-    constexpr int NU = NBATCH * 32 * 2;
     v4u kvr[4], vvr[4];
 #define AT_LOAD_KV(un) do { const int kvh_ = (un) & 1, b_ = (un) >> 6; const long row0_ = (long)b_ * SEQ + (long)(((un) >> 1) & 31) * 128; \
         _Pragma("unroll") for (int i = 0; i < 4; ++i) { const int c_ = F.tid + i * NTHR, r_ = c_ >> 3, ch_ = c_ & 7; const long grow_ = row0_ - 128 + r_; kvr[i] = (v4u){0u, 0u, 0u, 0u}; vvr[i] = (v4u){0u, 0u, 0u, 0u}; \
@@ -558,9 +576,9 @@
 #define AT_LOAD_Q(c, qq, tt) do { const size_t qrow_ = (size_t)(row0 + 32 * (c) + r32); const bf16_t* qp_ = Q + qrow_ * ldq + 64 * head + 8 * hi; const float* tb_ = TAB + qrow_ * 16; \
         qq[0] = *(const bf16x8*)qp_; qq[1] = *(const bf16x8*)(qp_ + 16); qq[2] = *(const bf16x8*)(qp_ + 32); qq[3] = *(const bf16x8*)(qp_ + 48); \
         tt[0] = *(const f32x4*)tb_; tt[1] = *(const f32x4*)(tb_ + 4); tt[2] = *(const f32x4*)(tb_ + 8); tt[3] = *(const f32x4*)(tb_ + 12); } while (0)
-    int unit = F.vcu;
-    if (unit < NU) AT_LOAD_KV(unit);
-    while (unit < NU) {
+    int unit = u_first; const int u_end = u_first + u_count * u_step;
+    if (unit < u_end) AT_LOAD_KV(unit);
+    while (unit < u_end) {
         const int kvh = unit & 1, nblk = (unit >> 1) & 31, b = unit >> 6;
         const long row0 = (long)b * SEQ + (long)nblk * 128;
         const int head = kvh * 8 + F.wave;
@@ -575,8 +593,8 @@
             vp[0 * AT_VP] = (bf16_t)(vv.x & 0xffffu); vp[1 * AT_VP] = (bf16_t)(vv.x >> 16); vp[2 * AT_VP] = (bf16_t)(vv.y & 0xffffu); vp[3 * AT_VP] = (bf16_t)(vv.y >> 16);
             vp[4 * AT_VP] = (bf16_t)(vv.z & 0xffffu); vp[5 * AT_VP] = (bf16_t)(vv.z >> 16); vp[6 * AT_VP] = (bf16_t)(vv.w & 0xffffu); vp[7 * AT_VP] = (bf16_t)(vv.w >> 16); }
         __syncthreads();
-        const int next = unit + F.G;
-        if (next < NU) AT_LOAD_KV(next);
+        const int next = unit + u_step;
+        if (next < u_end) AT_LOAD_KV(next);
         bf16_t* ob = BO + (size_t)row0 * DM + 64 * head;
         AT_LOAD_Q(1, qb, tb); attn_chunk(0, nblk, lane, qa[0], qa[1], qa[2], qa[3], ta[0], ta[1], ta[2], ta[3], sinkv, Ks, Vt, stg, wsf, ob);
         AT_LOAD_Q(2, qa, ta); attn_chunk(1, nblk, lane, qb[0], qb[1], qb[2], qb[3], tb[0], tb[1], tb[2], tb[3], sinkv, Ks, Vt, stg, wsf, ob + (size_t)32 * DM);
@@ -630,6 +648,25 @@
         GAS unsigned long long* o8 = (GAS unsigned long long*)(orow + (size_t)r * DM) + lane;
 #pragma unroll
         for (int j = 0; j < 4; ++j) o8[64 * j] = (unsigned long long)pk2(v[r][j].x, v[r][j].y) | ((unsigned long long)pk2(v[r][j].z, v[r][j].w) << 32); }
+}
+
+constexpr int RTAB_OFF = LDSCTL_OFF + 512, RTAB_UNITS = 12;
+static_assert(RTAB_OFF + RTAB_UNITS * 256 * 4 <= LDS_BYTES, "row-scale table fits behind the ring");
+template <class Sched> __device__ __forceinline__ void fill_rtab(Frame& F, const Sched& S, const float* src, const float* ssq) {
+    LAS float* rt = (LAS float*)(F.lds + RTAB_OFF);
+    pg8::Unit u;
+    if (src) { for (int i = 0; i < RTAB_UNITS && S.next(i, u); ++i) if (F.tid < 256) rt[i * 256 + F.tid] = src[u.pm * 256 + F.tid]; }
+    else {
+        const int row = F.tid >> 1, hf = F.tid & 1;
+        for (int i0 = 0; i0 < RTAB_UNITS; i0 += 4) { f32x4 p[4][2]; bool ok[4];
+#pragma unroll
+            for (int k = 0; k < 4; ++k) { ok[k] = S.next(i0 + k, u); if (ok[k]) { const float* sp = ssq + (size_t)(u.pm * 256 + row) * 16 + 8 * hf; p[k][0] = *(const f32x4*)sp; p[k][1] = *(const f32x4*)(sp + 4); } else { p[k][0] = (f32x4){1.f, 1.f, 1.f, 1.f}; p[k][1] = p[k][0]; } }
+#pragma unroll
+            for (int k = 0; k < 4; ++k) { float t = ((p[k][0].x + p[k][0].y) + (p[k][0].z + p[k][0].w)) + ((p[k][1].x + p[k][1].y) + (p[k][1].z + p[k][1].w)); t += __shfl_xor(t, 1);
+                if (ok[k] && hf == 0) rt[(i0 + k) * 256 + row] = __builtin_amdgcn_rsqf(t * (1.f / 1024.f) + EPS); }
+        }
+    }
+    __syncthreads();
 }
 
 struct Args { const void* in[16]; float* out; unsigned char* ws; double invf[8]; int ph_lo, ph_hi, li, flags; };
@@ -668,16 +705,8 @@
 
     if (IN(0)) {
         LAS float* scr = (LAS float*)(F.lds + F.wave * 16384);
-        constexpr int I_IN = (DM / 64) * (NIN / 32), I_P = (256 / 64) * (256 / 32), I_O = (DM / 64) * (DM / 32), I_U = (DM / 64) * (NUP / 32), I_D = (DFF / 64) * (DM / 32);
-        constexpr int NITEMS = I_IN + 4 * I_P + I_O + I_U + I_D;
-        for (int it = gw; it < NITEMS; it += NGW) {
-            int r = it;
-            if (r < I_IN) { p0_transpose_item(w_in, DM, NIN, Win_t, attn_norm, nullptr, scr, r, F.lane); continue; } r -= I_IN;
-            if (r < 4 * I_P) { const int g = r / I_P; p0_transpose_item(w_pool + (size_t)g * 65536, 256, 256, Wp_t + (size_t)g * 65536, nullptr, pool_scale + 256 * g, scr, r % I_P, F.lane); continue; } r -= 4 * I_P;
-            if (r < I_O) { p0_transpose_item(w_out, DM, DM, Wo_t, nullptr, nullptr, scr, r, F.lane); continue; } r -= I_O;
-            if (r < I_U) { p0_transpose_item(w_up, DM, NUP, Wu_t, ffn_norm, nullptr, scr, r, F.lane); continue; } r -= I_U;
-            p0_transpose_item(w_down, DFF, DM, Wd_t, nullptr, nullptr, scr, r, F.lane);
-        }
+        constexpr int I_IN = (DM / 64) * (NIN / 32);
+        for (int it = gw; it < I_IN; it += NGW) p0_transpose_item(w_in, DM, NIN, Win_t, attn_norm, nullptr, scr, it, F.lane);
         for (int m = 4 * gw; m < M; m += 4 * NGW) rows4_bf16_rs(F.lane, x + (size_t)m * DM, XB + (size_t)m * DM, R1 + m);
         for (int idx = gt; idx < M * 8; idx += GT) { const int m = idx >> 3, j = idx & 7;
             double rev = (double)positions[m] * args.invf[j]; rev -= floor(rev); const float fr = (float)rev;
@@ -687,23 +716,34 @@
     if (IN(1)) {
         pg8::Gemm g{DM, DM, DM, (size_t)128 * DM * 2, (size_t)32 * DM * 2};
         pg8::TileOrder S; S.init(M / 256, NIN / 256, F.G, (int)blockIdx.x, XB, Win_t, (size_t)256 * DM * 2, (size_t)256 * DM * 2, 0);
-        pg8::EpiIn E{R1, q_norm, k_norm, b_gate, U, QB, KB, VB, GB, TAB, args.flags};
+        fill_rtab(F, S, R1, nullptr);
+        pg8::EpiIn E{(const LAS float*)(F.lds + RTAB_OFF), q_norm, k_norm, b_gate, U, QB, KB, VB, GB, TAB, args.flags};
         pg8::gemm_phase<pg8::EpiIn, pg8::TileOrder, true>(F.lds, g, S, E);
+        {
+            constexpr int I_P = (256 / 64) * (256 / 32), I_O = (DM / 64) * (DM / 32), I_U = (DM / 64) * (NUP / 32), I_D = (DFF / 64) * (DM / 32), NREST = 4 * I_P + I_O + I_U + I_D;
+            const int rem = ((M / 256) * (NIN / 256)) % F.G, sidx = rem ? (int)blockIdx.x - rem : (int)blockIdx.x, nshort = rem ? F.G - rem : F.G;
+            if (sidx >= 0) { LAS float* scr = (LAS float*)(F.lds + F.wave * 16384);
+                for (int it = sidx * NWAVES + F.wave; it < NREST; it += nshort * NWAVES) { int r = it;
+                    if (r < 4 * I_P) { const int gq = r / I_P; p0_transpose_item(w_pool + (size_t)gq * 65536, 256, 256, Wp_t + (size_t)gq * 65536, nullptr, pool_scale + 256 * gq, scr, r % I_P, F.lane); continue; } r -= 4 * I_P;
+                    if (r < I_O) { p0_transpose_item(w_out, DM, DM, Wo_t, nullptr, nullptr, scr, r, F.lane); continue; } r -= I_O;
+                    if (r < I_U) { p0_transpose_item(w_up, DM, NUP, Wu_t, ffn_norm, nullptr, scr, r, F.lane); continue; } r -= I_U;
+                    p0_transpose_item(w_down, DFF, DM, Wd_t, nullptr, nullptr, scr, r, F.lane); } } }
         if (BOTH(1)) GRID_BAR();
     }
     if (IN(2)) {
         bf16_t* P = XB;
-        for (int wi = gw; wi < 8192; wi += NGW) { const int g = wi >> 11, tb = 2 * (wi & 2047) + (F.lane >> 5), ch = 32 * g + (F.lane & 31);
-            if (g == 0) pool_prep_item<0>(U, P, tb, ch); else if (g == 1) pool_prep_item<1>(U, P, tb, ch); else if (g == 2) pool_prep_item<2>(U, P, tb, ch); else pool_prep_item<3>(U, P, tb, ch); }
-        if (!(args.flags & 4)) attn_phase(F, QB, DM, KB, 128, VB, 128, TAB, sinks, BO);
+        { const int cid = F.vcu;
+            const int kvh = cid & 1, pr = (cid >> 1) & 15, b = cid >> 5, pm = b * 16 + pr;
+            for (int wi = F.wave; wi < 32; wi += NWAVES) { const int g = 2 * kvh + (wi >> 4), tb = pm * 32 + 2 * (wi & 15) + (F.lane >> 5), ch = 32 * g + (F.lane & 31);
+                if (g == 0) pool_prep_item<0>(U, P, tb, ch); else if (g == 1) pool_prep_item<1>(U, P, tb, ch); else if (g == 2) pool_prep_item<2>(U, P, tb, ch); else pool_prep_item<3>(U, P, tb, ch); }
+            if (!(args.flags & 4)) attn_phase(F, (b << 6) | (pr << 2) | kvh, 2, 2, QB, DM, KB, 128, VB, 128, TAB, sinks, BO);
+            VM_WAIT(); if (F.tid == 0) { __builtin_amdgcn_fence(__ATOMIC_ACQUIRE, "agent"); VM_WAIT(); } __syncthreads();
+            pg8::Gemm g{DM, 256, 256, (size_t)128 * DM * 2, (size_t)128 * 256 * 2};
+            pg8::PairOrder S{pm, 2 * kvh, (const char*)P, (const char*)Wp_t};
+            pg8::EpiMix E{GB, BO, AP};
+            pg8::gemm_phase<pg8::EpiMix, pg8::PairOrder, true>(F.lds, g, S, E);
+        }
         if (BOTH(2)) GRID_BAR();
-    }
-    if (IN(4)) {
-        pg8::Gemm g{DM, 256, 256, (size_t)128 * DM * 2, (size_t)128 * 256 * 2};
-        pg8::TileOrder S; S.init(M / 256, 4, F.G, (int)blockIdx.x, XB, Wp_t, (size_t)256 * DM * 2, (size_t)256 * 256 * 2, (size_t)256 * 2);
-        pg8::EpiMix E{GB, BO, AP};
-        pg8::gemm_phase<pg8::EpiMix, pg8::TileOrder, true>(F.lds, g, S, E);
-        if (BOTH(4)) GRID_BAR();
     }
     if (IN(6)) {
         pg8::Gemm g{DM, DM, DM, (size_t)128 * DM * 2, (size_t)128 * DM * 2};
@@ -715,7 +755,8 @@
     if (IN(8)) {
         pg8::Gemm g{DM, DM, DM, (size_t)4 * DM * 2, (size_t)DFF * DM * 2};
         pg8::TileOrder S; S.init(M / 256, DFF / 128, F.G, (int)blockIdx.x, XB, Wu_t, (size_t)256 * DM * 2, (size_t)128 * DM * 2, 0);
-        pg8::EpiConv E{SSQ, conv_w, conv_b, HACT, Y01, HALO, args.flags};
+        fill_rtab(F, S, nullptr, SSQ);
+        pg8::EpiConv E{(const LAS float*)(F.lds + RTAB_OFF), conv_w, conv_b, HACT, Y01, HALO, args.flags};
         pg8::gemm_phase<pg8::EpiConv, pg8::TileOrder, true>(F.lds, g, S, E);
         if (BOTH(8)) GRID_BAR();
     }
@@ -757,7 +798,8 @@
         if (hipGetDevice(&dev) != hipSuccess || hipDeviceGetAttribute(&cus, hipDeviceAttributeMultiprocessorCount, dev) != hipSuccess) { grid = -1; return; }
         if (hipFuncSetAttribute((const void*)mega_fwd, hipFuncAttributeMaxDynamicSharedMemorySize, LDS_BYTES) != hipSuccess) { fprintf(stderr, "kernel_launch: hipFuncSetAttribute failed\n"); grid = -1; return; }
         if (hipOccupancyMaxActiveBlocksPerMultiprocessor(&per_cu, (const void*)mega_fwd, NTHR, LDS_BYTES) != hipSuccess || per_cu < 1) { fprintf(stderr, "kernel_launch: occupancy query reports %d blocks per CU\n", per_cu); (void)hipGetLastError(); grid = -1; return; }
-        grid = cus;
+        if (cus < 256) { fprintf(stderr, "kernel_launch: built for a 256-CU device (got %d CUs); nothing launched\n", cus); grid = -1; return; }
+        grid = 256;
     }
     if (grid < 0) return;
     if (hipMemsetAsync((char*)d_ws + WS_CTL, 0, CTL_ZERO_BYTES, stream) != hipSuccess) return;
```

After: 1.030 ms. 1.05x faster.
